# Kernel optimization log

Measured on AMD Instinct MI355X. Metric: run time of the kernel, lower is better.

## Reference

```python
"""Hybrid decoder trunk: DEPTH layers of a single pre-RMSNorm mixer sub-layer with three parallel
causal token-mixer branches (differential attention, forgetting attention, dilated sliding-window
attention). All branches read the same normalised input through ONE combined input projection.
Each branch output is multiplied by a SiLU gate path (Mamba-block style), projected to D_MODEL,
gated per channel by a sigmoid gate computed from the input (Griffin-style merge), summed, and
sent through ONE output projection into a plain residual add. A final RMSNorm closes the trunk.

Inputs:  x (BATCH, SEQ, D_MODEL) float32 plus stacked per-layer parameters.
Output:  (BATCH, SEQ, D_MODEL).
"""
import math
import jax, jax.numpy as jnp
from jax import lax
import numpy as np

D_MODEL = 1024
BATCH = 8
SEQ = 4096
DEPTH = 2

HEAD_DIM = 64
BRANCH_WIDTH = D_MODEL // 2
DIFF_HEADS = BRANCH_WIDTH // (2 * HEAD_DIM)
DIFF_VDIM = 2 * HEAD_DIM
FOX_HEADS = BRANCH_WIDTH // HEAD_DIM
DIL_HEADS = BRANCH_WIDTH // HEAD_DIM
DIL_PATTERNS = ((128, 1), (512, 4), (2048, 16))
N_BRANCHES = 3
Q_BLOCK = 128
RMS_EPS = 1e-6
ALIBI_MAX_EXP = 8.0


_SPLITS = (
    ("diff_q", 2 * DIFF_HEADS * HEAD_DIM), ("diff_k", 2 * DIFF_HEADS * HEAD_DIM),
    ("diff_v", DIFF_HEADS * DIFF_VDIM), ("diff_z", BRANCH_WIDTH),
    ("fox_q", FOX_HEADS * HEAD_DIM), ("fox_k", FOX_HEADS * HEAD_DIM),
    ("fox_v", FOX_HEADS * HEAD_DIM), ("fox_f", FOX_HEADS), ("fox_z", BRANCH_WIDTH),
    ("dil_q", DIL_HEADS * HEAD_DIM), ("dil_k", DIL_HEADS * HEAD_DIM),
    ("dil_v", DIL_HEADS * HEAD_DIM), ("dil_z", BRANCH_WIDTH),
    ("merge_g", N_BRANCHES * D_MODEL),
)
_NAMES = [n for n, _ in _SPLITS]
_OFFSETS = [int(o) for o in np.cumsum([w for _, w in _SPLITS])[:-1]]
IN_WIDTH = int(sum(w for _, w in _SPLITS))


def rmsnorm(x, g):
    xf = x.astype(jnp.float32)
    y = xf * lax.rsqrt(jnp.mean(xf * xf, axis=-1, keepdims=True) + RMS_EPS)
    return (y * g.astype(jnp.float32)).astype(x.dtype)


def alibi_slopes(n_heads):
    return jnp.asarray(np.power(2.0, -ALIBI_MAX_EXP * np.arange(1, n_heads + 1) / n_heads), dtype=jnp.float32)


def causal_sweep(block_fn, seq_len):
    return jnp.concatenate([block_fn(s, s + Q_BLOCK) for s in range(0, seq_len, Q_BLOCK)], axis=1)


def diff_attention(q, k, v, lam, slopes):
    seq_len = q.shape[1]
    scale = HEAD_DIM ** -0.5

    def block(start, end):
        s = jnp.einsum('bqhcd,bkhcd->bhcqk', q[:, start:end], k[:, :end]).astype(jnp.float32) * scale
        dist = (jnp.arange(start, end)[:, None] - jnp.arange(end)[None, :]).astype(jnp.float32)
        s = s - slopes[:, None, None, None] * dist
        s = jnp.where(dist >= 0, s, -jnp.inf)
        p = jax.nn.softmax(s, axis=-1)
        pd = p[:, :, 0] - lam * p[:, :, 1]
        return jnp.einsum('bhqk,bkhe->bqhe', pd, v[:, :end].astype(jnp.float32))

    return causal_sweep(block, seq_len)


def forgetting_attention(q, k, v, cum_logf):
    seq_len = q.shape[1]
    scale = HEAD_DIM ** -0.5
    c = cum_logf.transpose(0, 2, 1)

    def block(start, end):
        s = jnp.einsum('bqhd,bkhd->bhqk', q[:, start:end], k[:, :end]).astype(jnp.float32) * scale
        s = s + c[:, :, start:end, None] - c[:, :, None, :end]
        causal = jnp.arange(start, end)[:, None] >= jnp.arange(end)[None, :]
        s = jnp.where(causal, s, -jnp.inf)
        p = jax.nn.softmax(s, axis=-1)
        return jnp.einsum('bhqk,bkhd->bqhd', p, v[:, :end].astype(jnp.float32))

    return causal_sweep(block, seq_len)


def dilated_pattern(q, k, v, window, dilation, slopes):
    """Causal sliding window of `window` tokens sampled every `dilation` tokens (plus self).
    Keys are gathered by stride: positions t = m*dilation + r are regrouped by residue r, so the
    pattern is a banded window of window//dilation steps on each residue subsequence.
    Returns unnormalised numerator (B,S,H,hd), row max (B,S,H), softmax denominator (B,S,H)."""
    B, S, H, E = q.shape
    n = S // dilation
    L = window // dilation
    n_pad = -(-n // L) * L
    nb = n_pad // L
    scale = HEAD_DIM ** -0.5

    def to_sub(a):
        a = a.reshape(B, n, dilation, H, E).transpose(0, 2, 3, 1, 4)
        a = jnp.pad(a, ((0, 0), (0, 0), (0, 0), (0, n_pad - n), (0, 0)))
        return a.reshape(B, dilation, H, nb, L, E)

    def with_prev(a):
        prev = jnp.pad(a[:, :, :, :-1], ((0, 0), (0, 0), (0, 0), (1, 0), (0, 0), (0, 0)))
        return jnp.concatenate([prev, a], axis=4)

    qs = to_sub(q)
    kk = with_prev(to_sub(k))
    vv = with_prev(to_sub(v))
    s = jnp.einsum('brhnqe,brhnke->brhnqk', qs, kk).astype(jnp.float32) * scale
    i = jnp.arange(L)[:, None]
    j = jnp.arange(2 * L)[None, :]
    delta = L + i - j
    blk = jnp.arange(nb)[:, None, None]
    valid = (delta >= 0) & (delta <= L) & (blk * L + j - L >= 0)
    s = s - slopes[:, None, None, None] * (dilation * delta).astype(jnp.float32)
    s = jnp.where(valid, s, -jnp.inf)
    m = jnp.max(s, axis=-1, keepdims=True)
    e = jnp.exp(s - m)
    den = jnp.sum(e, axis=-1, keepdims=True)
    num = jnp.einsum('brhnqk,brhnke->brhnqe', e, vv.astype(jnp.float32))

    def from_sub(a):
        F = a.shape[-1]
        a = a.reshape(B, dilation, H, n_pad, F)[:, :, :, :n]
        return a.transpose(0, 3, 1, 2, 4).reshape(B, S, H, F)

    return from_sub(num), from_sub(m)[..., 0], from_sub(den)[..., 0]


def dilated_attention(q, k, v, slopes):
    res = [dilated_pattern(q, k, v, w, d, slopes) for w, d in DIL_PATTERNS]
    mx = jnp.max(jnp.stack([r[1] for r in res], axis=0), axis=0)
    num = sum(jnp.exp(r[1] - mx)[..., None] * r[0] for r in res)
    den = sum(jnp.exp(r[1] - mx) * r[2] for r in res)
    return num / den[..., None]


def setup_inputs(seed: int = 0) -> dict:
    key = jax.random.key(seed)
    ks = jax.random.split(key, 10)
    f32 = jnp.float32
    x = jax.random.normal(ks[0], (BATCH, SEQ, D_MODEL), f32)
    norm_g = 1.0 + 0.05 * jax.random.normal(ks[1], (DEPTH, D_MODEL), f32)
    w_in = jax.random.normal(ks[2], (DEPTH, D_MODEL, IN_WIDTH), f32) * D_MODEL ** -0.5
    fox_fb = jax.random.uniform(ks[3], (DEPTH, FOX_HEADS), f32, minval=1.0, maxval=4.0)
    diff_lam = 0.1 * jax.random.normal(ks[4], (DEPTH, 4, HEAD_DIM), f32)
    diff_norm_g = 1.0 + 0.05 * jax.random.normal(ks[5], (DEPTH, DIFF_HEADS * DIFF_VDIM), f32)
    w_branch = jax.random.normal(ks[6], (DEPTH, N_BRANCHES, BRANCH_WIDTH, D_MODEL), f32) * BRANCH_WIDTH ** -0.5
    w_out = jax.random.normal(ks[7], (DEPTH, D_MODEL, D_MODEL), f32) * D_MODEL ** -0.5
    final_g = 1.0 + 0.05 * jax.random.normal(ks[8], (D_MODEL,), f32)
    return {"x": x, "norm_g": norm_g, "w_in": w_in, "fox_fb": fox_fb, "diff_lam": diff_lam,
            "diff_norm_g": diff_norm_g, "w_branch": w_branch, "w_out": w_out, "final_g": final_g}


def reference(x, norm_g, w_in, fox_fb, diff_lam, diff_norm_g, w_branch, w_out, final_g):
    B, S, _ = x.shape
    diff_slopes = alibi_slopes(DIFF_HEADS)
    dil_slopes = alibi_slopes(DIL_HEADS)
    for l in range(DEPTH):
        h = rmsnorm(x, norm_g[l])
        proj = h @ w_in[l]
        p = dict(zip(_NAMES, jnp.split(proj, _OFFSETS, axis=-1)))

        lam_init = 0.8 - 0.6 * math.exp(-0.3 * l)
        dl = diff_lam[l].astype(jnp.float32)
        lam = jnp.exp(jnp.sum(dl[0] * dl[1])) - jnp.exp(jnp.sum(dl[2] * dl[3])) + lam_init
        qa = p["diff_q"].reshape(B, S, DIFF_HEADS, 2, HEAD_DIM)
        ka = p["diff_k"].reshape(B, S, DIFF_HEADS, 2, HEAD_DIM)
        va = p["diff_v"].reshape(B, S, DIFF_HEADS, DIFF_VDIM)
        oa = diff_attention(qa, ka, va, lam, diff_slopes)
        oa = rmsnorm(oa, diff_norm_g[l].reshape(DIFF_HEADS, DIFF_VDIM)) * (1.0 - lam_init)
        ya = oa.reshape(B, S, BRANCH_WIDTH).astype(x.dtype) * jax.nn.silu(p["diff_z"])

        logf = jax.nn.log_sigmoid(p["fox_f"].astype(jnp.float32) + fox_fb[l].astype(jnp.float32))
        cum_logf = jnp.cumsum(logf, axis=1)
        qb = p["fox_q"].reshape(B, S, FOX_HEADS, HEAD_DIM)
        kb = p["fox_k"].reshape(B, S, FOX_HEADS, HEAD_DIM)
        vb = p["fox_v"].reshape(B, S, FOX_HEADS, HEAD_DIM)
        ob = forgetting_attention(qb, kb, vb, cum_logf)
        yb = ob.reshape(B, S, BRANCH_WIDTH).astype(x.dtype) * jax.nn.silu(p["fox_z"])

        qc = p["dil_q"].reshape(B, S, DIL_HEADS, HEAD_DIM)
        kc = p["dil_k"].reshape(B, S, DIL_HEADS, HEAD_DIM)
        vc = p["dil_v"].reshape(B, S, DIL_HEADS, HEAD_DIM)
        oc = dilated_attention(qc, kc, vc, dil_slopes)
        yc = oc.reshape(B, S, BRANCH_WIDTH).astype(x.dtype) * jax.nn.silu(p["dil_z"])

        y = jnp.stack([ya, yb, yc], axis=2)
        gates = jax.nn.sigmoid(p["merge_g"]).reshape(B, S, N_BRANCHES, D_MODEL)
        branch = jnp.einsum('bsne,nef->bsnf', y, w_branch[l])
        merged = jnp.sum(gates * branch, axis=2)
        x = x + merged @ w_out[l]
    return rmsnorm(x, final_g)
```

## Files before the change

### kernel.hip

```cpp
#include <hip/hip_runtime.h>
#include <cstdio>
#include <cstdint>

constexpr int NB = 8, SEQ = 4096, DM = 1024, MTOK = NB * SEQ, NLAYER = 2, INW = 9224, BW = 512;
constexpr float LOG2E = 1.4426950408889634f;
constexpr float QSCALE = 0.125f * LOG2E;
constexpr float RMS_EPS = 1e-6f;
constexpr size_t MiB = 1u << 20;
constexpr size_t WS_CTL = 0;
constexpr size_t WS_ALIBI = 512 * 1024;
constexpr size_t WS_W = 1 * MiB, W_LAYER = 23 * MiB;
constexpr size_t W_QKV = 0, W_ZG = 9 * MiB, W_B = 18 * MiB, W_O = 21 * MiB;
constexpr size_t WS_LOGF = 47 * MiB, WS_CL2 = 48 * MiB, WS_LSE = 49 * MiB;
constexpr size_t WS_XN = 52 * MiB;
constexpr size_t WS_QKV = 116 * MiB, QKV_BUF = 32 * MiB;
constexpr size_t WS_GATES = WS_QKV + 3 * QKV_BUF;
constexpr size_t WS_DILO = 404 * MiB;
constexpr size_t WS_END = 500 * MiB;
constexpr size_t CTL_ZERO_BYTES = 65536;
constexpr int CW_BAR = 4096;
constexpr int CW_QUEUE = 64;
constexpr int CW_LAM = 256;
namespace pg8 {
#define PG8_LAS __attribute__((address_space(3)))
typedef unsigned short bf16_t;
typedef short bf16x8 __attribute__((ext_vector_type(8)));
typedef float f32x4 __attribute__((ext_vector_type(4)));
typedef unsigned u32x4 __attribute__((ext_vector_type(4)));
constexpr int BM = 256, BK = 64, HALF = 128, HTB = HALF * BK * 2  , STAGE_BYTES = 8 * HTB, NXCD = 8, WGM = 8;

__host__ __device__ __forceinline__ int lds_byte(int r, int c) { const int st = (r >> 4) * 2 + (c >> 5), rr = r & 15, cc = c & 31, ob = rr * 64 + cc * 2; return st * 1024 + (ob ^ (((ob >> 9) & 1) << 5)); }
__host__ __device__ __forceinline__ void stage_rc(int b, int& R, int& C) { const int st = b / 1024, sb = b % 1024, swz = sb ^ (((sb >> 9) & 1) << 5); R = (st >> 1) * 16 + swz / 64; C = (st & 1) * 32 + (swz % 64) / 2; }
__host__ __device__ __forceinline__ int perm32(int rho) { const int n = rho >> 4, i = rho & 15; return 8 * (i >> 2) + 4 * n + (i & 3); }

struct Unit { int pm, pn; };
struct Gemm { const bf16_t* A; const bf16_t* Bt; int M, N, K; };

struct StaticOrder {
    int nM, nN, nwg, G, c;
    __host__ __device__ void init(int M, int N, int G_, int c_) { nM = M / BM; nN = N / BM; nwg = nM * nN; G = G_; c = c_; }
    __host__ __device__ bool next(int i, Unit& u) const {
        const long L = (long)i * G + c; if (L >= nwg) return false;
        int wgid = (int)L; { const int q = nwg / NXCD, r = nwg % NXCD, xcd = wgid % NXCD, off = wgid / NXCD; wgid = (xcd < r ? xcd * (q + 1) : r * (q + 1) + (xcd - r) * q) + off; }
        const int nig = WGM * nN, gid = wgid / nig, fm = gid * WGM, gsz = (nM - fm) < WGM ? (nM - fm) : WGM;
        u.pm = fm + ((wgid % nig) % gsz); u.pn = (wgid % nig) / gsz; return true;
    }
    __device__ __forceinline__ void a_ready(const Unit&) const {}
    __device__ __forceinline__ void done(const Unit&) const {}
};

__device__ __forceinline__ unsigned cvt_pk_bf16(float lo, float hi) { typedef float f32x2_t __attribute__((ext_vector_type(2))); typedef __bf16 bf16x2_t __attribute__((ext_vector_type(2)));
    f32x2_t v = {lo, hi}; bf16x2_t b = __builtin_convertvector(v, bf16x2_t); return __builtin_bit_cast(unsigned, b); }
__device__ __forceinline__ void unpack8(const u32x4 w, float (&f)[8]) {
    f[0] = __uint_as_float(w.x << 16); f[1] = __uint_as_float(w.x & 0xffff0000u); f[2] = __uint_as_float(w.y << 16); f[3] = __uint_as_float(w.y & 0xffff0000u);
    f[4] = __uint_as_float(w.z << 16); f[5] = __uint_as_float(w.z & 0xffff0000u); f[6] = __uint_as_float(w.w << 16); f[7] = __uint_as_float(w.w & 0xffff0000u); }
__device__ __forceinline__ u32x4 pack8(const float (&f)[8]) { u32x4 w; w.x = cvt_pk_bf16(f[0], f[1]); w.y = cvt_pk_bf16(f[2], f[3]); w.z = cvt_pk_bf16(f[4], f[5]); w.w = cvt_pk_bf16(f[6], f[7]); return w; }
__device__ __forceinline__ float sigmoid_f(float x) { return __builtin_amdgcn_rcpf(1.f + __builtin_amdgcn_exp2f(-x * LOG2E)); }

struct EpiQKV {
    static constexpr bool PERM = true, AFTER_DRAIN = false;
    bf16_t* base;
    __device__ __forceinline__ void operator()(const f32x4 (&acc)[2][2][4][2], const Unit& u, int wr, int wc, int fr, int fq) const {
        const int row0 = u.pm * BM + wr * 64 + fr;
        bf16_t* b = base + (size_t)(u.pn >> 1) * ((size_t)MTOK * 512);
        const float sc = u.pn < 6 ? QSCALE : 1.f;
        const int col0 = (u.pn & 1) * 256 + wc * 32 + 8 * fq;
#pragma unroll
        for (int ai = 0; ai < 2; ++ai)
#pragma unroll
            for (int m = 0; m < 4; ++m) { bf16_t* rowp = b + (size_t)(row0 + ai * HALF + m * 16) * 512 + col0;
#pragma unroll
                for (int bj = 0; bj < 2; ++bj) { f32x4 v0 = acc[ai][bj][m][0], v1 = acc[ai][bj][m][1]; asm volatile("" : "+v"(v0), "+v"(v1)); v0 = v0 * sc; v1 = v1 * sc;
                    float f[8] = {v0[0], v0[1], v0[2], v0[3], v1[0], v1[1], v1[2], v1[3]};
                    *(u32x4*)(rowp + bj * HALF) = pack8(f); }
                asm volatile("" ::: "memory"); }
    }
};

struct EpiZG {
    static constexpr bool PERM = true, AFTER_DRAIN = false;
    bf16_t* qkv; bf16_t* gates; const bf16_t* dilo; const float* lse;
    __device__ __forceinline__ void operator()(const f32x4 (&acc)[2][2][4][2], const Unit& u, int wr, int wc, int fr, int fq) const {
        const int row0 = u.pm * BM + wr * 64 + fr;
        if (u.pn < 4) {
            bf16_t* yb = qkv + (size_t)(u.pn >> 1) * ((size_t)MTOK * 512);
            const unsigned off0 = (unsigned)row0 * 512u + (unsigned)((u.pn & 1) * 256 + wc * 32 + 8 * fq);
#pragma unroll
            for (int ai = 0; ai < 2; ++ai) {
                u32x4 ov[4][2];
#pragma unroll
                for (int m = 0; m < 4; ++m)
#pragma unroll
                    for (int bj = 0; bj < 2; ++bj) ov[m][bj] = *(const u32x4*)(yb + off0 + (unsigned)((ai * HALF + m * 16) * 512 + bj * HALF));
                asm volatile("" ::: "memory");
#pragma unroll
                for (int m = 0; m < 4; ++m) {
#pragma unroll
                    for (int bj = 0; bj < 2; ++bj) { const unsigned off = off0 + (unsigned)((ai * HALF + m * 16) * 512 + bj * HALF); float o[8];
                        unpack8(ov[m][bj], o);
                        const f32x4 z0 = acc[ai][bj][m][0], z1 = acc[ai][bj][m][1];
                        f32x4 e0 = z0 * (-LOG2E), e1 = z1 * (-LOG2E); asm volatile("" : "+v"(e0), "+v"(e1));
#pragma unroll
                        for (int i = 0; i < 4; ++i) { e0[i] = __builtin_amdgcn_exp2f(e0[i]); e1[i] = __builtin_amdgcn_exp2f(e1[i]); }
                        e0 = e0 + 1.f; e1 = e1 + 1.f; asm volatile("" : "+v"(e0), "+v"(e1));
#pragma unroll
                        for (int i = 0; i < 4; ++i) { e0[i] = __builtin_amdgcn_rcpf(e0[i]); e1[i] = __builtin_amdgcn_rcpf(e1[i]); }
                        const f32x4 o0 = {o[0], o[1], o[2], o[3]}, o1 = {o[4], o[5], o[6], o[7]};
                        const f32x4 y0 = (o0 * z0) * e0, y1 = (o1 * z1) * e1;
                        const float y[8] = {y0[0], y0[1], y0[2], y0[3], y1[0], y1[1], y1[2], y1[3]};
                        *(u32x4*)(yb + off) = pack8(y); }
                    asm volatile("" ::: "memory"); } }
        } else if (u.pn < 6) {
            bf16_t* yb = qkv + (size_t)2 * ((size_t)MTOK * 512);
            const unsigned off0 = (unsigned)row0 * 512u + (unsigned)((u.pn & 1) * 256 + wc * 32 + 8 * fq);
            const int hd0 = (u.pn & 1) * 4 + (wc >> 1);
#pragma unroll
            for (int ai = 0; ai < 2; ++ai)
#pragma unroll
                for (int m = 0; m < 4; ++m) {
                    u32x4 dv[2][3]; float lv[2][3]; const int rr = ai * HALF + m * 16;
#pragma unroll
                    for (int bj = 0; bj < 2; ++bj) { const unsigned off = off0 + (unsigned)(rr * 512 + bj * HALF);
#pragma unroll
                        for (int p = 0; p < 3; ++p) { dv[bj][p] = *(const u32x4*)(dilo + (size_t)p * ((size_t)MTOK * 512) + off); lv[bj][p] = lse[((size_t)p * MTOK + (size_t)(row0 + rr)) * 8 + hd0 + 2 * bj]; } }
                    asm volatile("" ::: "memory");
#pragma unroll
                    for (int bj = 0; bj < 2; ++bj) { const unsigned off = off0 + (unsigned)(rr * 512 + bj * HALF);
                        const float l0 = lv[bj][0], l1 = lv[bj][1], l2 = lv[bj][2]; const float mx = fmaxf(fmaxf(l0, l1), l2);
                        float w0 = __builtin_amdgcn_exp2f(l0 - mx), w1 = __builtin_amdgcn_exp2f(l1 - mx), w2 = __builtin_amdgcn_exp2f(l2 - mx);
                        const float inv = 1.f / (w0 + w1 + w2); w0 *= inv; w1 *= inv; w2 *= inv;
                        float a0[8], a1[8], a2[8]; unpack8(dv[bj][0], a0); unpack8(dv[bj][1], a1); unpack8(dv[bj][2], a2);
                        const f32x4 z0 = acc[ai][bj][m][0], z1 = acc[ai][bj][m][1];
                        f32x4 e0 = z0 * (-LOG2E), e1 = z1 * (-LOG2E); asm volatile("" : "+v"(e0), "+v"(e1));
#pragma unroll
                        for (int i = 0; i < 4; ++i) { e0[i] = __builtin_amdgcn_exp2f(e0[i]); e1[i] = __builtin_amdgcn_exp2f(e1[i]); }
                        e0 = e0 + 1.f; e1 = e1 + 1.f; asm volatile("" : "+v"(e0), "+v"(e1));
#pragma unroll
                        for (int i = 0; i < 4; ++i) { e0[i] = __builtin_amdgcn_rcpf(e0[i]); e1[i] = __builtin_amdgcn_rcpf(e1[i]); }
                        const f32x4 o0 = (f32x4){a0[0], a0[1], a0[2], a0[3]} * w0 + (f32x4){a1[0], a1[1], a1[2], a1[3]} * w1 + (f32x4){a2[0], a2[1], a2[2], a2[3]} * w2;
                        const f32x4 o1 = (f32x4){a0[4], a0[5], a0[6], a0[7]} * w0 + (f32x4){a1[4], a1[5], a1[6], a1[7]} * w1 + (f32x4){a2[4], a2[5], a2[6], a2[7]} * w2;
                        const f32x4 y0 = (o0 * z0) * e0, y1 = (o1 * z1) * e1;
                        const float y[8] = {y0[0], y0[1], y0[2], y0[3], y1[0], y1[1], y1[2], y1[3]};
                        *(u32x4*)(yb + off) = pack8(y); }
                    asm volatile("" ::: "memory"); }
        } else {
            const unsigned off0 = (unsigned)row0 * 3072u + (unsigned)((u.pn - 6) * 256 + wc * 32 + 8 * fq);
#pragma unroll
            for (int ai = 0; ai < 2; ++ai)
#pragma unroll
                for (int m = 0; m < 4; ++m) {
#pragma unroll
                    for (int bj = 0; bj < 2; ++bj) { const unsigned off = off0 + (unsigned)((ai * HALF + m * 16) * 3072 + bj * HALF);
                        f32x4 e0 = acc[ai][bj][m][0] * (-LOG2E), e1 = acc[ai][bj][m][1] * (-LOG2E); asm volatile("" : "+v"(e0), "+v"(e1));
#pragma unroll
                        for (int i = 0; i < 4; ++i) { e0[i] = __builtin_amdgcn_exp2f(e0[i]); e1[i] = __builtin_amdgcn_exp2f(e1[i]); }
                        e0 = e0 + 1.f; e1 = e1 + 1.f; asm volatile("" : "+v"(e0), "+v"(e1));
                        float g[8] = {__builtin_amdgcn_rcpf(e0[0]), __builtin_amdgcn_rcpf(e0[1]), __builtin_amdgcn_rcpf(e0[2]), __builtin_amdgcn_rcpf(e0[3]), __builtin_amdgcn_rcpf(e1[0]), __builtin_amdgcn_rcpf(e1[1]), __builtin_amdgcn_rcpf(e1[2]), __builtin_amdgcn_rcpf(e1[3])};
                        *(u32x4*)(gates + off) = pack8(g); }
                    asm volatile("" ::: "memory"); }
        }
    }
};

template <int NBR> struct EpiBranch {
    static constexpr bool PERM = true, AFTER_DRAIN = false;
    const bf16_t* gates; bf16_t* merged;
    __device__ __forceinline__ void operator()(const f32x4 (&acc)[2][2][4][2], const Unit& u, int wr, int wc, int fr, int fq) const {
        const int row0 = u.pm * BM + wr * 64 + fr; const int col0 = u.pn * BM + wc * 32 + 8 * fq;
#pragma unroll
        for (int ai = 0; ai < 2; ++ai) {
            u32x4 gv[4][2], mv[4][2];
#pragma unroll
            for (int m = 0; m < 4; ++m)
#pragma unroll
                for (int bj = 0; bj < 2; ++bj) { const int row = row0 + ai * HALF + m * 16, col = col0 + bj * HALF;
                    gv[m][bj] = *(const u32x4*)(gates + (size_t)row * 3072 + NBR * 1024 + col);
                    if (NBR > 0) mv[m][bj] = *(const u32x4*)(merged + (size_t)row * 1024 + col); }
            asm volatile("" ::: "memory");
#pragma unroll
            for (int m = 0; m < 4; ++m) { const int row = row0 + ai * HALF + m * 16;
#pragma unroll
                for (int bj = 0; bj < 2; ++bj) { const int col = col0 + bj * HALF;
                    float g[8]; unpack8(gv[m][bj], g);
                    f32x4 v0 = acc[ai][bj][m][0], v1 = acc[ai][bj][m][1]; asm volatile("" : "+v"(v0), "+v"(v1));
                    float r[8] = {g[0] * v0[0], g[1] * v0[1], g[2] * v0[2], g[3] * v0[3], g[4] * v1[0], g[5] * v1[1], g[6] * v1[2], g[7] * v1[3]};
                    bf16_t* mp = merged + (size_t)row * 1024 + col;
                    if (NBR > 0) { float old[8]; unpack8(mv[m][bj], old);
#pragma unroll
                        for (int i = 0; i < 8; ++i) r[i] += old[i]; }
                    *(u32x4*)mp = pack8(r); }
                asm volatile("" ::: "memory"); } }
    }
};

struct EpiOut {
    static constexpr bool PERM = false, AFTER_DRAIN = false;
    const float* xin; float* xout;
    __device__ __forceinline__ void operator()(const f32x4 (&acc)[2][2][4][2], const Unit& u, int wr, int wc, int fr, int fq) const {
        const int row0 = u.pm * BM + wr * 64 + fr; const int col0 = u.pn * BM + wc * 32 + 4 * fq;
#pragma unroll
        for (int ai = 0; ai < 2; ++ai) {
            f32x4 xv[4][2][2];
#pragma unroll
            for (int m = 0; m < 4; ++m)
#pragma unroll
                for (int bj = 0; bj < 2; ++bj)
#pragma unroll
                    for (int n = 0; n < 2; ++n) xv[m][bj][n] = *(const f32x4*)(xin + (size_t)(row0 + ai * HALF + m * 16) * 1024 + col0 + bj * HALF + n * 16);
            asm volatile("" ::: "memory");
#pragma unroll
            for (int m = 0; m < 4; ++m) { const size_t off = (size_t)(row0 + ai * HALF + m * 16) * 1024 + col0;
#pragma unroll
                for (int bj = 0; bj < 2; ++bj)
#pragma unroll
                    for (int n = 0; n < 2; ++n) { const size_t o2 = off + bj * HALF + n * 16; *(f32x4*)(xout + o2) = xv[m][bj][n] + acc[ai][bj][m][n]; }
                asm volatile("" ::: "memory"); } }
    }
};


template <class Epi, class Sched, bool ALIGN_EPI = false, bool SP2 = false>
__device__ __forceinline__ void gemm_phase(PG8_LAS unsigned char* lds, const Gemm g, const Sched& S, const Epi& E) {
    int tid_l = threadIdx.x; asm volatile("" : "+v"(tid_l));
    const int tid = tid_l, wid = __builtin_amdgcn_readfirstlane(tid >> 6), lane = tid & 63, wr = wid >> 2, wc = wid & 3, fr = lane & 15, fq = lane >> 4;
    const int K = g.K, nt = K / BK;
    unsigned voffA[2], voffB[2];
#pragma unroll
    for (int i = 0; i < 2; ++i) { int R, C; stage_rc(tid * 16 + i * 8192, R, C); const int Rb = Epi::PERM ? ((R & ~31) + perm32(R & 31)) : R;
        voffA[i] = (unsigned)(R * K + C) * 2u; voffB[i] = (unsigned)(Rb * K + C) * 2u; }
    const size_t kstep = (size_t)(BK * 2);
    const size_t hstep = (size_t)HALF * K * 2;
    const size_t tstep = 2 * hstep;
    const unsigned ldsw = (unsigned)wid * 1024u;
    const int aoff = lds_byte(wr * 64 + fr, fq * 8), boff = lds_byte(wc * 32 + fr, fq * 8);
#define PG8_SA(b, h) (((b) * 2 + (h)) * HTB)
#define PG8_SB(b, h) ((4 + (b) * 2 + (h)) * HTB)
#define PG8_STAGE(bufoff, gbase, voff) do { _Pragma("unroll") for (int _i = 0; _i < 2; ++_i) \
        __builtin_amdgcn_global_load_lds((const unsigned*)((const char*)(gbase) + (voff)[_i]), (PG8_LAS unsigned*)(lds + (bufoff) + ldsw + _i * 8192), 16, 0, 0); } while (0)
#define PG8_LDA(dst, b, h) do { _Pragma("unroll") for (int m = 0; m < 4; ++m) _Pragma("unroll") for (int k = 0; k < 2; ++k) dst[m][k] = *(const PG8_LAS bf16x8*)(lds + PG8_SA(b, h) + aoff + m * 2048 + k * 1024); } while (0)
#define PG8_LDB(dst, b, h) do { _Pragma("unroll") for (int n = 0; n < 2; ++n) _Pragma("unroll") for (int k = 0; k < 2; ++k) dst[n][k] = *(const PG8_LAS bf16x8*)(lds + PG8_SB(b, h) + boff + n * 2048 + k * 1024); } while (0)
#define PG8_MMA(ai, bj, At, Bt) do { __builtin_amdgcn_s_setprio(1); _Pragma("unroll") for (int m = 0; m < 4; ++m) _Pragma("unroll") for (int n = 0; n < 2; ++n) _Pragma("unroll") for (int k = 0; k < 2; ++k) \
        acc[ai][bj][m][n] = __builtin_amdgcn_mfma_f32_16x16x32_bf16(Bt[n][k], At[m][k], acc[ai][bj][m][n], 0, 0, 0); __builtin_amdgcn_s_setprio(0); } while (0)
#define PG8_WAIT_V(n) asm volatile("s_waitcnt vmcnt(" #n ")" ::: "memory")
#define PG8_WAIT_L(n) asm volatile("s_waitcnt lgkmcnt(" #n ")" ::: "memory")
#define PG8_BAR __builtin_amdgcn_s_barrier()
#define PG8_SCHED __builtin_amdgcn_sched_barrier(0)
    Unit cur, nxt; int ui = 0;
    if (!S.next(0, cur)) return;
    f32x4 acc[2][2][4][2];
#pragma unroll
    for (int a = 0; a < 2; ++a)
#pragma unroll
        for (int b = 0; b < 2; ++b)
#pragma unroll
            for (int m = 0; m < 4; ++m)
#pragma unroll
                for (int n = 0; n < 2; ++n) acc[a][b][m][n] = (f32x4){0.f, 0.f, 0.f, 0.f};
    bf16x8 At[4][2], B0[2][2], B1[2][2];
    const char* cA = (const char*)g.A + (size_t)cur.pm * tstep; const char* cB = (const char*)g.Bt + (size_t)cur.pn * tstep;
    S.a_ready(cur);
    if constexpr (SP2) {
        PG8_STAGE(PG8_SB(0, 0), cB, voffB); PG8_STAGE(PG8_SB(0, 1), cB + hstep, voffB); PG8_STAGE(PG8_SA(0, 0), cA, voffA); PG8_STAGE(PG8_SA(0, 1), cA + hstep, voffA);
        if (wr == 1) PG8_BAR;
        PG8_WAIT_V(2); PG8_BAR;
        PG8_STAGE(PG8_SB(1, 0), cB + kstep, voffB); PG8_STAGE(PG8_SA(1, 0), cA + kstep, voffA); PG8_STAGE(PG8_SB(1, 1), cB + hstep + kstep, voffB);
        PG8_WAIT_V(6); PG8_BAR;
    } else {
        PG8_STAGE(PG8_SB(0, 0), cB, voffB); PG8_STAGE(PG8_SA(0, 0), cA, voffA); PG8_STAGE(PG8_SB(0, 1), cB + hstep, voffB); PG8_STAGE(PG8_SA(0, 1), cA + hstep, voffA);
        if (wr == 1) PG8_BAR;
        PG8_WAIT_V(4); PG8_BAR;
        PG8_STAGE(PG8_SB(1, 0), cB + kstep, voffB); PG8_STAGE(PG8_SA(1, 0), cA + kstep, voffA); PG8_STAGE(PG8_SB(1, 1), cB + hstep + kstep, voffB);
        PG8_WAIT_V(6); PG8_BAR;
    }
    for (;;) {
        const bool has_next = S.next(ui + 1, nxt);
        const char* nA = has_next ? (const char*)g.A + (size_t)nxt.pm * tstep : cA; const char* nB = has_next ? (const char*)g.Bt + (size_t)nxt.pn * tstep : cB;
        for (int t = 0; t < nt; t += 2) {
            const bool last = (t == nt - 2);
            const char* a1 = cA + (size_t)(t + 1) * kstep;
            const char* a2 = last ? nA : cA + (size_t)(t + 2) * kstep; const char* b2 = last ? nB : cB + (size_t)(t + 2) * kstep;
            const char* a3 = a2 + kstep; const char* b3 = b2 + kstep;
            if (last && has_next) S.a_ready(nxt);
            if constexpr (SP2) {
            PG8_LDB(B0, 0, 0); PG8_LDB(B1, 0, 1); PG8_SCHED; PG8_LDA(At, 0, 0); PG8_STAGE(PG8_SA(1, 1), a1 + hstep, voffA);
            PG8_WAIT_V(8); PG8_WAIT_L(0); PG8_BAR; PG8_MMA(0, 0, At, B0); PG8_MMA(0, 1, At, B1); PG8_BAR; PG8_SCHED;
            PG8_LDA(At, 0, 1); PG8_STAGE(PG8_SB(0, 0), b2, voffB); PG8_STAGE(PG8_SB(0, 1), b2 + hstep, voffB); PG8_STAGE(PG8_SA(0, 0), a2, voffA);
            PG8_WAIT_V(8); PG8_WAIT_L(0); PG8_BAR; PG8_MMA(1, 0, At, B0); PG8_MMA(1, 1, At, B1); PG8_BAR; PG8_SCHED;
            PG8_LDB(B0, 1, 0); PG8_LDB(B1, 1, 1); PG8_SCHED; PG8_LDA(At, 1, 0); PG8_STAGE(PG8_SA(0, 1), a2 + hstep, voffA);
            PG8_WAIT_V(8); PG8_WAIT_L(0); PG8_BAR; PG8_MMA(0, 0, At, B0); PG8_MMA(0, 1, At, B1); PG8_BAR; PG8_SCHED;
            PG8_LDA(At, 1, 1); PG8_STAGE(PG8_SB(1, 0), b3, voffB); PG8_STAGE(PG8_SB(1, 1), b3 + hstep, voffB); PG8_STAGE(PG8_SA(1, 0), a3, voffA);
            PG8_WAIT_V(8); PG8_WAIT_L(0); PG8_BAR; PG8_MMA(1, 0, At, B0); PG8_MMA(1, 1, At, B1); PG8_BAR; PG8_SCHED;
            } else {
            PG8_LDB(B0, 0, 0); PG8_SCHED; PG8_LDA(At, 0, 0); PG8_STAGE(PG8_SA(1, 1), a1 + hstep, voffA);
            PG8_WAIT_L(8); PG8_BAR; PG8_WAIT_L(0); PG8_MMA(0, 0, At, B0); PG8_BAR; PG8_SCHED;
            PG8_LDB(B1, 0, 1); PG8_STAGE(PG8_SB(0, 0), b2, voffB);
            PG8_BAR; PG8_WAIT_L(0); PG8_MMA(0, 1, At, B1); PG8_BAR;
            PG8_LDA(At, 0, 1); PG8_STAGE(PG8_SA(0, 0), a2, voffA);
            PG8_BAR; PG8_WAIT_L(0); PG8_MMA(1, 0, At, B0); PG8_BAR; PG8_SCHED;
            PG8_STAGE(PG8_SB(0, 1), b2 + hstep, voffB);
            PG8_WAIT_V(6); PG8_BAR; PG8_MMA(1, 1, At, B1); PG8_BAR;
            PG8_LDB(B0, 1, 0); PG8_SCHED; PG8_LDA(At, 1, 0); PG8_STAGE(PG8_SA(0, 1), a2 + hstep, voffA);
            PG8_WAIT_L(8); PG8_BAR; PG8_WAIT_L(0); PG8_MMA(0, 0, At, B0); PG8_BAR; PG8_SCHED;
            PG8_LDB(B1, 1, 1); PG8_STAGE(PG8_SB(1, 0), b3, voffB);
            PG8_BAR; PG8_WAIT_L(0); PG8_MMA(0, 1, At, B1); PG8_BAR;
            PG8_LDA(At, 1, 1); PG8_STAGE(PG8_SA(1, 0), a3, voffA);
            PG8_BAR; PG8_WAIT_L(0); PG8_MMA(1, 0, At, B0); PG8_BAR; PG8_SCHED;
            PG8_STAGE(PG8_SB(1, 1), b3 + hstep, voffB);
            PG8_WAIT_V(6); PG8_BAR; PG8_MMA(1, 1, At, B1); PG8_BAR;
            }
        }
        if constexpr (ALIGN_EPI) { if (wr == 0) PG8_BAR; }
        if constexpr (!Epi::AFTER_DRAIN) { E(acc, cur, wr, wc, fr, fq); S.done(cur); }
        if (!has_next) break;
#pragma unroll
        for (int a = 0; a < 2; ++a)
#pragma unroll
            for (int b = 0; b < 2; ++b)
#pragma unroll
                for (int m = 0; m < 4; ++m)
#pragma unroll
                    for (int n = 0; n < 2; ++n) acc[a][b][m][n] = (f32x4){0.f, 0.f, 0.f, 0.f};
        cur = nxt; cA = nA; cB = nB; ++ui;
        if constexpr (ALIGN_EPI) { if (wr == 1) PG8_BAR; }
    }
    PG8_WAIT_V(0);
    if constexpr (!ALIGN_EPI) { if (wr == 0) PG8_BAR; }
    PG8_BAR;
    if constexpr (Epi::AFTER_DRAIN) { E.fused(acc, cur, wr, wc, fr, fq, lds, wid, lane); S.done(cur); }
#undef PG8_SA
#undef PG8_SB
#undef PG8_STAGE
#undef PG8_LDA
#undef PG8_LDB
#undef PG8_MMA
#undef PG8_WAIT_V
#undef PG8_WAIT_L
#undef PG8_BAR
#undef PG8_SCHED
}
}

namespace att {
#define LAS __attribute__((address_space(3)))
typedef unsigned short bf16_t;
typedef short bf16x8 __attribute__((ext_vector_type(8)));
typedef short s16x4 __attribute__((ext_vector_type(4)));
typedef short v4i16_t __attribute__((ext_vector_type(4)));
typedef float f32x16 __attribute__((ext_vector_type(16)));
typedef float f32x4 __attribute__((ext_vector_type(4)));
typedef unsigned u32x4 __attribute__((ext_vector_type(4)));
typedef unsigned u32x2 __attribute__((ext_vector_type(2)));
constexpr int L_K = 0, L_V = 16384, L_B = 49152, L_MISC = 49152 + 512;
constexpr float ATT_THR = 64.f;
constexpr int L2_K = 0, L2_V = 32768;
constexpr int L_OA = 65536;
constexpr int ATT_LDS_BYTES = L_OA + 65536;

__device__ __forceinline__ int crow(int r, int hi) { return (r & 3) + 8 * (r >> 2) + 4 * hi; }
__device__ __forceinline__ unsigned cvtpk(float lo, float hi) { typedef float f32x2_t __attribute__((ext_vector_type(2))); typedef __bf16 bf16x2_t __attribute__((ext_vector_type(2)));
    f32x2_t v = {lo, hi}; bf16x2_t b = __builtin_convertvector(v, bf16x2_t); return __builtin_bit_cast(unsigned, b); }
__device__ __forceinline__ s16x4 vtr(const LAS char* p) { return __builtin_bit_cast(s16x4, __builtin_amdgcn_ds_read_tr16_b64_v4i16((LAS v4i16_t*)p)); }
typedef float f32x8_t __attribute__((ext_vector_type(8))); typedef float f32x4_t __attribute__((ext_vector_type(4))); typedef float f32x2_t __attribute__((ext_vector_type(2)));
__device__ __forceinline__ float hsum16(const f32x16 s) {
    const f32x8_t a = __builtin_shufflevector(s, s, 0, 1, 2, 3, 4, 5, 6, 7) + __builtin_shufflevector(s, s, 8, 9, 10, 11, 12, 13, 14, 15);
    const f32x4_t b = __builtin_shufflevector(a, a, 0, 1, 2, 3) + __builtin_shufflevector(a, a, 4, 5, 6, 7);
    const f32x2_t c = __builtin_shufflevector(b, b, 0, 1) + __builtin_shufflevector(b, b, 2, 3);
    return c[0] + c[1]; }
__device__ __forceinline__ float half_max(float v) { auto rr = __builtin_amdgcn_permlane32_swap(__float_as_uint(v), __float_as_uint(v), false, false); return fmaxf(__uint_as_float(rr[0]), __uint_as_float(rr[1])); }
__device__ __forceinline__ float half_sum(float v) { auto rr = __builtin_amdgcn_permlane32_swap(__float_as_uint(v), __float_as_uint(v), false, false); return __uint_as_float(rr[0]) + __uint_as_float(rr[1]); }
#define MFMA32(a, b, c) __builtin_amdgcn_mfma_f32_32x32x16_bf16(a, b, c, 0, 0, 0)

struct PassArgs {
    const bf16_t* q;
    const bf16_t* k;
    const bf16_t* v;
    long kpitch;
    const float* kbias;
    float qbias;
    float slope2;
    int q0;
};

template <int DV, int MODE>
__device__ __forceinline__ void attn_pass(LAS char* lds, const PassArgs& a, f32x16 (&o)[DV / 32], float& m_out, float& l_out, const int tid) {
    const int lane = tid & 63, r32 = lane & 31, hi = lane >> 5;
    const int w = __builtin_amdgcn_readfirstlane(tid >> 6);
    const int qw0 = a.q0 + 32 * w, myq = qw0 + r32;
    const int t_begin = (MODE == 2 && a.q0 >= 256) ? ((a.q0 - 128) >> 6) : 0;
    const int t_end = (a.q0 + 256) >> 6;
    const int tw_hi = (qw0 + 31) >> 6;
    const int tw_lo = (MODE == 2 && qw0 > 128) ? ((qw0 - 128) >> 6) : 0;
    bf16x8 qf[4];
#pragma unroll
    for (int d0 = 0; d0 < 4; ++d0) qf[d0] = *(const bf16x8*)(a.q + d0 * 16 + hi * 8);
#pragma unroll
    for (int i = 0; i < DV / 32; ++i)
#pragma unroll
        for (int g = 0; g < 16; ++g) o[i][g] = 0.f;
    float m = -1e30f, l = 0.f;
    f32x16 kc;
#pragma unroll
    for (int g = 0; g < 16; ++g) kc[g] = (MODE == 1) ? 0.f : a.slope2 * (float)((g & 3) + 8 * (g >> 2) + 4 * hi);
    const bf16_t* ksrc = a.k + (long)lane * a.kpitch + 8 * w;
    const bf16_t* vsrc = a.v + (long)(16 * (w & 3) + (lane >> 2)) * a.kpitch + 32 * (w >> 2) + 8 * (lane & 3);
    const long tstride = 64 * a.kpitch;
#define ATT_ISSUE(t, buf) do { \
        __builtin_amdgcn_global_load_lds((const unsigned*)(ksrc + (long)(t) * tstride), (LAS unsigned*)(lds + L_K + (buf) * 8192 + w * 1024), 16, 0, 0); \
        __builtin_amdgcn_global_load_lds((const unsigned*)(vsrc + (long)(t) * tstride), (LAS unsigned*)(lds + L_V + (buf) * 16384 + w * 1024), 16, 0, 0); \
        if (DV == 128) __builtin_amdgcn_global_load_lds((const unsigned*)(vsrc + (long)(t) * tstride + 64), (LAS unsigned*)(lds + L_V + (buf) * 16384 + (w + 8) * 1024), 16, 0, 0); \
        if (MODE == 1) { if (w == 0) __builtin_amdgcn_global_load_lds((const unsigned*)(a.kbias + (t) * 64 + lane), (LAS unsigned*)(lds + L_B + (buf) * 256), 4, 0, 0); } \
    } while (0)
    ATT_ISSUE(t_begin, 0);
    __syncthreads();
    const int vlane = ((lane >> 4) & 1) * 32 + (lane & 3) * 8 + (4 * hi + ((lane & 15) >> 2)) * 64;
    for (int t = t_begin; t < t_end; ++t) {
        const int buf = (t - t_begin) & 1;
        if (t + 1 < t_end) ATT_ISSUE(t + 1, buf ^ 1);
        if (t >= tw_lo && t <= tw_hi) {
            const LAS char* kb = lds + L_K + buf * 8192 + hi * 1024 + r32 * 16;
            f32x16 p0, p1;
#pragma unroll
            for (int d0 = 0; d0 < 4; ++d0) {
                const bf16x8 k0 = *(const LAS bf16x8*)(kb + d0 * 2048), k1 = *(const LAS bf16x8*)(kb + d0 * 2048 + 512);
                if (d0 == 0) { p0 = MFMA32(k0, qf[0], kc); p1 = MFMA32(k1, qf[0], kc); }
                else { p0 = MFMA32(k0, qf[d0], p0); p1 = MFMA32(k1, qf[d0], p1); }
            }
            __builtin_amdgcn_sched_barrier(0);
            float base, c32 = 0.f;
            if (MODE == 1) {
                const LAS char* bb = lds + L_B + buf * 256 + hi * 16;
#pragma unroll
                for (int gq = 0; gq < 4; ++gq) {
                    const f32x4 c0 = *(const LAS f32x4*)(bb + gq * 32), c1 = *(const LAS f32x4*)(bb + 128 + gq * 32);
#pragma unroll
                    for (int j = 0; j < 4; ++j) { p0[4 * gq + j] -= c0[j]; p1[4 * gq + j] -= c1[j]; }
                }
                base = a.qbias;
            } else {
                base = a.slope2 * (float)(64 * t - myq); c32 = 32.f * a.slope2;
            }
            const bool bnd = (64 * t + 63 > qw0) || (MODE == 2 && 64 * t < qw0 + 31 - 128);
            if (bnd) {
                const int dq = myq - 64 * t - 4 * hi;
#pragma unroll
                for (int g = 0; g < 16; ++g) {
                    const int cg = (g & 3) + 8 * (g >> 2);
                    const bool v0 = MODE == 2 ? ((unsigned)(dq - cg) <= 128u) : (cg <= dq);
                    const bool v1 = MODE == 2 ? ((unsigned)(dq - cg - 32) <= 128u) : (cg + 32 <= dq);
                    p0[g] = v0 ? p0[g] : -INFINITY; p1[g] = v1 ? p1[g] : -INFINITY;
                }
            }
            float mx0 = p0[0], mx1 = p1[0];
#pragma unroll
            for (int g = 1; g < 16; ++g) { mx0 = fmaxf(mx0, p0[g]); mx1 = fmaxf(mx1, p1[g]); }
            float mx = half_max(fmaxf(mx0, mx1 + c32));
            const float mt_ = mx + base; const float mnew = (mt_ > m + ATT_THR) ? mt_ : m;
            const float alpha = __builtin_amdgcn_exp2f(m - mnew);
            const float mb = mnew - base, mb1 = mb - c32;
            { float nmb = -mb, nmb1 = -mb1; asm volatile("" : "+v"(nmb), "+v"(nmb1)); p0 = p0 + nmb; p1 = p1 + nmb1; }
#pragma unroll
            for (int g = 0; g < 16; ++g) { p0[g] = __builtin_amdgcn_exp2f(p0[g]); p1[g] = __builtin_amdgcn_exp2f(p1[g]); }
            const float ps = hsum16(p0 + p1);
            l = l * alpha + ps;
            if (__any(mnew > m)) {
#pragma unroll
                for (int i = 0; i < DV / 32; ++i)
#pragma unroll
                    for (int g = 0; g < 16; ++g) o[i][g] *= alpha;
            }
            m = mnew;
            u32x4 pw[4];
#pragma unroll
            for (int j = 0; j < 4; ++j) { pw[0][j] = cvtpk(p0[2 * j], p0[2 * j + 1]); pw[1][j] = cvtpk(p0[8 + 2 * j], p0[9 + 2 * j]); pw[2][j] = cvtpk(p1[2 * j], p1[2 * j + 1]); pw[3][j] = cvtpk(p1[8 + 2 * j], p1[9 + 2 * j]); }
            __builtin_amdgcn_sched_barrier(0);
            const LAS char* vb = lds + L_V + buf * 16384 + vlane;
            s16x4 lo_[2][DV / 32], hh_[2][DV / 32];
#pragma unroll
            for (int i = 0; i < DV / 32; ++i) { lo_[0][i] = vtr(vb + i * 4096); hh_[0][i] = vtr(vb + i * 4096 + 512); }
#pragma unroll
            for (int ks = 0; ks < 4; ++ks) {
                if (ks + 1 < 4) {
#pragma unroll
                    for (int i = 0; i < DV / 32; ++i) { lo_[(ks + 1) & 1][i] = vtr(vb + i * 4096 + (ks + 1) * 1024); hh_[(ks + 1) & 1][i] = vtr(vb + i * 4096 + (ks + 1) * 1024 + 512); }
                }
#pragma unroll
                for (int i = 0; i < DV / 32; ++i) { const s16x4 lo = lo_[ks & 1][i], hh = hh_[ks & 1][i]; const bf16x8 vf = (bf16x8){lo[0], lo[1], lo[2], lo[3], hh[0], hh[1], hh[2], hh[3]};
                    o[i] = MFMA32(vf, __builtin_bit_cast(bf16x8, pw[ks]), o[i]); }
                __builtin_amdgcn_sched_barrier(0);
            }
        }
        __syncthreads();
    }
#undef ATT_ISSUE
    m_out = m; l_out = l;
}


__device__ __forceinline__ void diff_unit(LAS char* lds, int b, int h, int qb, bf16_t* DQ, const bf16_t* DK, const bf16_t* DVb, float lam, float post, const float* gn) {
    int tid = threadIdx.x; asm volatile("" : "+v"(tid));
    const int lane = tid & 63, r32 = lane & 31, hi = lane >> 5;
    const int w = __builtin_amdgcn_readfirstlane(tid >> 6);
    const int q0 = qb * 256, myq = q0 + 32 * w + r32;
    const size_t tok0 = (size_t)b * SEQ;
    PassArgs a; a.kpitch = 512; a.kbias = nullptr; a.qbias = 0.f; a.q0 = q0;
    a.slope2 = __builtin_amdgcn_exp2f(-2.f * (float)(h + 1)) * LOG2E;
    a.q = DQ + (tok0 + myq) * 512 + (2 * h) * 64; a.k = DK + tok0 * 512 + (2 * h) * 64; a.v = DVb + tok0 * 512 + h * 128;
    f32x16 ob[4]; float m, l;
    LAS u32x4* oas = (LAS u32x4*)(lds + L_OA + w * 8192) + lane;
    attn_pass<128, 0>(lds, a, ob, m, l, tid);
    { const float inv = 1.f / half_sum(l);
#pragma unroll
      for (int i = 0; i < 4; ++i)
#pragma unroll
          for (int jj = 0; jj < 2; ++jj) { u32x4 wv;
#pragma unroll
              for (int j = 0; j < 4; ++j) wv[j] = cvtpk(ob[i][8 * jj + 2 * j] * inv, ob[i][8 * jj + 2 * j + 1] * inv);
              oas[(i * 2 + jj) * 64] = wv; } }
    a.q += 64; a.k += 64;
    attn_pass<128, 0>(lds, a, ob, m, l, tid);
    { const float f = lam / half_sum(l); float ss = 0.f;
#pragma unroll
      for (int i = 0; i < 4; ++i)
#pragma unroll
          for (int jj = 0; jj < 2; ++jj) { const u32x4 wv = oas[(i * 2 + jj) * 64];
#pragma unroll
              for (int j = 0; j < 4; ++j) { const float a0 = __uint_as_float(wv[j] << 16), a1 = __uint_as_float(wv[j] & 0xffff0000u); const int g = 8 * jj + 2 * j;
                  ob[i][g] = a0 - f * ob[i][g]; ob[i][g + 1] = a1 - f * ob[i][g + 1]; ss += ob[i][g] * ob[i][g] + ob[i][g + 1] * ob[i][g + 1]; } }
      ss = half_sum(ss);
      const float rr = post / sqrtf(ss * (1.f / 128.f) + RMS_EPS);
      bf16_t* orow = DQ + (tok0 + myq) * 512 + h * 128;
#pragma unroll
      for (int i = 0; i < 4; ++i)
#pragma unroll
          for (int gq = 0; gq < 4; ++gq) { const int dv0 = 32 * i + 8 * gq + 4 * hi; const f32x4 g4 = *(const f32x4*)(gn + dv0);
              u32x2 wv; wv.x = cvtpk(ob[i][4 * gq] * rr * g4[0], ob[i][4 * gq + 1] * rr * g4[1]); wv.y = cvtpk(ob[i][4 * gq + 2] * rr * g4[2], ob[i][4 * gq + 3] * rr * g4[3]);
              *(u32x2*)(orow + dv0) = wv; } }
}

__device__ __forceinline__ void store_o64(bf16_t* orow, const f32x16 (&o)[2], float inv, int hi) {
#pragma unroll
    for (int i = 0; i < 2; ++i)
#pragma unroll
        for (int gq = 0; gq < 4; ++gq) { const int dv0 = 32 * i + 8 * gq + 4 * hi;
            u32x2 wv; wv.x = cvtpk(o[i][4 * gq] * inv, o[i][4 * gq + 1] * inv); wv.y = cvtpk(o[i][4 * gq + 2] * inv, o[i][4 * gq + 3] * inv);
            *(u32x2*)(orow + dv0) = wv; }
}

__device__ __forceinline__ void fox_unit(LAS char* lds, int b, int h, int qb, bf16_t* FQ, const bf16_t* FK, const bf16_t* FV, const float* cl2) {
    int tid = threadIdx.x; asm volatile("" : "+v"(tid));
    const int lane = tid & 63, r32 = lane & 31, hi = lane >> 5;
    const int w = __builtin_amdgcn_readfirstlane(tid >> 6);
    const int q0 = qb * 256, myq = q0 + 32 * w + r32;
    const size_t tok0 = (size_t)b * SEQ;
    PassArgs a; a.kpitch = 512; a.kbias = cl2; a.qbias = cl2[myq]; a.slope2 = 0.f; a.q0 = q0;
    a.q = FQ + (tok0 + myq) * 512 + h * 64; a.k = FK + tok0 * 512 + h * 64; a.v = FV + tok0 * 512 + h * 64;
    f32x16 o[2]; float m, l;
    attn_pass<64, 1>(lds, a, o, m, l, tid);
    store_o64(FQ + (tok0 + myq) * 512 + h * 64, o, 1.f / half_sum(l), hi);
}

__device__ __forceinline__ void dil_pass2h(LAS char* lds, const PassArgs& a, f32x16 (&o)[2], float& m_out, float& l_out, const int tid) {
    const int lane = tid & 63, r32 = lane & 31, hi = lane >> 5;
    const int w = __builtin_amdgcn_readfirstlane(tid >> 6);
    const int wq = (w & 1) | ((w >> 2) << 1), hs = (w >> 1) & 1;
    const int qw0 = a.q0 + 32 * wq, myq = qw0 + r32;
    const int t_begin = a.q0 >= 128 ? ((a.q0 - 128) >> 6) : 0;
    const int t_end = (a.q0 + 128) >> 6;
    const int tw_hi = (qw0 + 31) >> 6;
    const int tw_lo = qw0 > 128 ? ((qw0 - 128) >> 6) : 0;
    bf16x8 qf[4];
#pragma unroll
    for (int d0 = 0; d0 < 4; ++d0) qf[d0] = *(const bf16x8*)(a.q + d0 * 16 + hi * 8);
#pragma unroll
    for (int i = 0; i < 2; ++i)
#pragma unroll
        for (int g = 0; g < 16; ++g) o[i][g] = 0.f;
    float m = -1e30f, l = 0.f;
    f32x16 kc;
#pragma unroll
    for (int g = 0; g < 16; ++g) kc[g] = a.slope2 * (float)((g & 3) + 8 * (g >> 2) + 4 * hi);
    const bf16_t* ksrc = a.k + (long)lane * a.kpitch + 8 * w;
    const bf16_t* vsrc = a.v + (long)(16 * (w & 3) + (lane >> 2)) * a.kpitch + 32 * (w >> 2) + 8 * (lane & 3);
    const long tstride = 64 * a.kpitch;
#define D2_ISSUE(t, buf) do { \
        __builtin_amdgcn_global_load_lds((const unsigned*)(ksrc + (long)(t) * tstride), (LAS unsigned*)(lds + L2_K + (buf) * 16384 + w * 1024), 16, 0, 0); \
        __builtin_amdgcn_global_load_lds((const unsigned*)(ksrc + (long)(t) * tstride + 64), (LAS unsigned*)(lds + L2_K + (buf) * 16384 + 8192 + w * 1024), 16, 0, 0); \
        __builtin_amdgcn_global_load_lds((const unsigned*)(vsrc + (long)(t) * tstride), (LAS unsigned*)(lds + L2_V + (buf) * 16384 + w * 1024), 16, 0, 0); \
        __builtin_amdgcn_global_load_lds((const unsigned*)(vsrc + (long)(t) * tstride + 64), (LAS unsigned*)(lds + L2_V + (buf) * 16384 + (w + 8) * 1024), 16, 0, 0); \
    } while (0)
    D2_ISSUE(t_begin, 0);
    __syncthreads();
    const int vlane = ((lane >> 4) & 1) * 32 + (lane & 3) * 8 + (4 * hi + ((lane & 15) >> 2)) * 64;
    for (int t = t_begin; t < t_end; ++t) {
        const int buf = (t - t_begin) & 1;
        if (t + 1 < t_end) D2_ISSUE(t + 1, buf ^ 1);
        if (t >= tw_lo && t <= tw_hi) {
            const LAS char* kb = lds + L2_K + buf * 16384 + hs * 8192 + hi * 1024 + r32 * 16;
            f32x16 p0, p1;
#pragma unroll
            for (int d0 = 0; d0 < 4; ++d0) {
                const bf16x8 k0 = *(const LAS bf16x8*)(kb + d0 * 2048), k1 = *(const LAS bf16x8*)(kb + d0 * 2048 + 512);
                if (d0 == 0) { p0 = MFMA32(k0, qf[0], kc); p1 = MFMA32(k1, qf[0], kc); }
                else { p0 = MFMA32(k0, qf[d0], p0); p1 = MFMA32(k1, qf[d0], p1); }
            }
            __builtin_amdgcn_sched_barrier(0);
            const float base = a.slope2 * (float)(64 * t - myq), c32 = 32.f * a.slope2;
            const bool bnd = (64 * t + 63 > qw0) || (64 * t < qw0 + 31 - 128);
            if (bnd) {
                const int dq = myq - 64 * t - 4 * hi;
#pragma unroll
                for (int g = 0; g < 16; ++g) {
                    const int cg = (g & 3) + 8 * (g >> 2);
                    const bool v0 = (unsigned)(dq - cg) <= 128u, v1 = (unsigned)(dq - cg - 32) <= 128u;
                    p0[g] = v0 ? p0[g] : -INFINITY; p1[g] = v1 ? p1[g] : -INFINITY;
                }
            }
            float mx0 = p0[0], mx1 = p1[0];
#pragma unroll
            for (int g = 1; g < 16; ++g) { mx0 = fmaxf(mx0, p0[g]); mx1 = fmaxf(mx1, p1[g]); }
            const float mx = half_max(fmaxf(mx0, mx1 + c32));
            const float mt_ = mx + base; const float mnew = (mt_ > m + ATT_THR) ? mt_ : m;
            const float alpha = __builtin_amdgcn_exp2f(m - mnew);
            const float mb = mnew - base, mb1 = mb - c32;
            { float nmb = -mb, nmb1 = -mb1; asm volatile("" : "+v"(nmb), "+v"(nmb1)); p0 = p0 + nmb; p1 = p1 + nmb1; }
#pragma unroll
            for (int g = 0; g < 16; ++g) { p0[g] = __builtin_amdgcn_exp2f(p0[g]); p1[g] = __builtin_amdgcn_exp2f(p1[g]); }
            const float ps = hsum16(p0 + p1);
            l = l * alpha + ps;
            if (__any(mnew > m)) {
#pragma unroll
                for (int i = 0; i < 2; ++i)
#pragma unroll
                    for (int g = 0; g < 16; ++g) o[i][g] *= alpha;
            }
            m = mnew;
            u32x4 pw[4];
#pragma unroll
            for (int j = 0; j < 4; ++j) { pw[0][j] = cvtpk(p0[2 * j], p0[2 * j + 1]); pw[1][j] = cvtpk(p0[8 + 2 * j], p0[9 + 2 * j]); pw[2][j] = cvtpk(p1[2 * j], p1[2 * j + 1]); pw[3][j] = cvtpk(p1[8 + 2 * j], p1[9 + 2 * j]); }
            __builtin_amdgcn_sched_barrier(0);
            const LAS char* vb = lds + L2_V + buf * 16384 + hs * 8192 + vlane;
#pragma unroll
            for (int ks = 0; ks < 4; ++ks)
#pragma unroll
                for (int i = 0; i < 2; ++i) {
                    const s16x4 lo = vtr(vb + i * 4096 + ks * 1024), hh = vtr(vb + i * 4096 + ks * 1024 + 512);
                    const bf16x8 vf = (bf16x8){lo[0], lo[1], lo[2], lo[3], hh[0], hh[1], hh[2], hh[3]};
                    o[i] = MFMA32(vf, __builtin_bit_cast(bf16x8, pw[ks]), o[i]);
                }
        }
        __syncthreads();
    }
#undef D2_ISSUE
    m_out = m; l_out = l;
}
__device__ __forceinline__ void dil_unit(LAS char* lds, int p, int b, int hp, int r, int blk, const bf16_t* CQ, const bf16_t* CK, const bf16_t* CV, bf16_t* dilo, float* lse) {
    int tid = threadIdx.x; asm volatile("" : "+v"(tid));
    const int lane = tid & 63, r32 = lane & 31, hi = lane >> 5;
    const int w = __builtin_amdgcn_readfirstlane(tid >> 6);
    const int d = 1 << (2 * p), h = 2 * hp + ((w >> 1) & 1);
    const int q0 = blk * 128, myq = q0 + 32 * ((w & 1) | ((w >> 2) << 1)) + r32;
    const size_t tok0 = (size_t)b * SEQ, tok = tok0 + (size_t)myq * d + r;
    PassArgs a; a.kpitch = 512L * d; a.kbias = nullptr; a.qbias = 0.f; a.q0 = q0;
    a.slope2 = __builtin_amdgcn_exp2f(-(float)(h + 1)) * LOG2E * (float)d;
    a.q = CQ + tok * 512 + h * 64; a.k = CK + (tok0 + r) * 512 + hp * 128; a.v = CV + (tok0 + r) * 512 + hp * 128;
    f32x16 o[2]; float m, l;
    dil_pass2h(lds, a, o, m, l, tid);
    const float lt = half_sum(l);
    store_o64(dilo + ((size_t)p * MTOK + tok) * 512 + h * 64, o, 1.f / lt, hi);
    if (hi == 0) lse[((size_t)p * MTOK + tok) * 8 + h] = m + log2f(lt);
}
constexpr int N_DIFF_UNITS = 512, N_FOX_UNITS = 1024, N_DIL_UNITS = 3072, N_ATT_UNITS = N_DIFF_UNITS + N_FOX_UNITS + N_DIL_UNITS;
#undef LAS
}

namespace af {
#define LAS __attribute__((address_space(3)))
typedef unsigned short bf16_t;
using bf16x8=__attribute__((ext_vector_type(8)))short;
using s16x4=__attribute__((ext_vector_type(4)))short;
using f32x16=__attribute__((ext_vector_type(16)))float;
using f32x4=__attribute__((ext_vector_type(4)))float;
using u32x4=__attribute__((ext_vector_type(4)))unsigned;
constexpr int PITCH=512;
constexpr int NW=8,QBLK=32,QB=QBLK*NW,KVBLK=64;
__device__ __forceinline__ int crow(int r,int hi){return (r&3)+8*(r>>2)+4*hi;}
#define SBAR() __builtin_amdgcn_sched_barrier(0)
__device__ __forceinline__ void cmask(f32x16&p0,f32x16&p1,int jb,int qrel,int hi){
  const float NEG=-INFINITY; int kb=64*jb+4*hi;
  #pragma unroll
  for(int r=0;r<16;++r){int kv=kb+(r&3)+8*(r>>2); if(kv>qrel)p0[r]=NEG; if(kv+32>qrel)p1[r]=NEG;}
}
constexpr int NSLOT=3, SLOTB=8192;
constexpr int LDS_K=0, LDS_V=NSLOT*SLOTB, LDS_WS=2*NSLOT*SLOTB, LDS_BIAS=LDS_WS+NW*64*4, LDS_OST=LDS_BIAS+NW*3*256, LDS_MISC=LDS_OST+2*NW*4096, LDS_BYTES=LDS_MISC+64;
__device__ __forceinline__ void glds16(const void*sbase,unsigned voff,unsigned lds_dst){unsigned keep;
  asm volatile("s_mov_b32 %0, m0\n\ts_mov_b32 m0, %3\n\ts_nop 4\n\tglobal_load_lds_dwordx4 %1, %2\n\ts_mov_b32 m0, %0":"=&s"(keep):"v"(voff),"s"(sbase),"s"(lds_dst):"memory");}
__device__ __forceinline__ void glds4(const void*sbase,unsigned voff,unsigned lds_dst){unsigned keep;
  asm volatile("s_mov_b32 %0, m0\n\ts_mov_b32 m0, %3\n\ts_nop 4\n\tglobal_load_lds_dword %1, %2\n\ts_mov_b32 m0, %0":"=&s"(keep):"v"(voff),"s"(sbase),"s"(lds_dst):"memory");}
__device__ __forceinline__ float max3f(float a,float b,float c){float r;asm("v_max3_f32 %0, %1, %2, %3":"=v"(r):"v"(a),"v"(b),"v"(c));return r;}
__device__ __forceinline__ float max2f(float a,float b){float r;asm("v_max_f32_e32 %0, %1, %2":"=v"(r):"v"(a),"v"(b));return r;}
__device__ __forceinline__ float fadd_s(float a,float b){float r;asm("v_add_f32_e32 %0, %1, %2":"=v"(r):"v"(a),"v"(b));return r;}
__device__ __forceinline__ float fsub_s(float a,float b){float r;asm("v_sub_f32_e32 %0, %1, %2":"=v"(r):"v"(a),"v"(b));return r;}
typedef float f32x2_t __attribute__((ext_vector_type(2))); typedef __bf16 bf16x2_t __attribute__((ext_vector_type(2)));
__device__ __forceinline__ unsigned cvtpk_s(float lo,float hi){f32x2_t v={lo,hi};bf16x2_t b=__builtin_convertvector(v,bf16x2_t);return __builtin_bit_cast(unsigned,b);}
#define WAIT_BAR(N) asm volatile("s_waitcnt vmcnt(" #N ") lgkmcnt(0)\n\ts_barrier":::"memory")
typedef LAS const char* lds_cptr;
typedef short v4i16_t __attribute__((ext_vector_type(4)));
__device__ __forceinline__ void qkt(f32x16&p0,f32x16&p1,lds_cptr Kslot,const bf16x8*qr,int r32,int hi){
  const lds_cptr kb=Kslot+hi*1024+r32*16;
  #pragma unroll
  for(int d0=0;d0<4;++d0){
    const bf16x8 b0=*(const LAS bf16x8*)(kb+d0*2048);
    const bf16x8 b1=*(const LAS bf16x8*)(kb+d0*2048+512);
    p0=__builtin_amdgcn_mfma_f32_32x32x16_bf16(b0,qr[d0],p0,0,0,0);p1=__builtin_amdgcn_mfma_f32_32x32x16_bf16(b1,qr[d0],p1,0,0,0);}
}
__device__ __forceinline__ void kload8(bf16x8*kf,lds_cptr kp){
  kf[0]=*(const LAS bf16x8*)(kp);      kf[1]=*(const LAS bf16x8*)(kp+512);
  kf[2]=*(const LAS bf16x8*)(kp+2048); kf[3]=*(const LAS bf16x8*)(kp+2560);
  kf[4]=*(const LAS bf16x8*)(kp+4096); kf[5]=*(const LAS bf16x8*)(kp+4608);
  kf[6]=*(const LAS bf16x8*)(kp+6144); kf[7]=*(const LAS bf16x8*)(kp+6656);
}
__device__ __forceinline__ void kload2(bf16x8*kf,lds_cptr kp,int j){ kf[2*j]=*(const LAS bf16x8*)(kp+j*2048); kf[2*j+1]=*(const LAS bf16x8*)(kp+j*2048+512); }
__device__ __forceinline__ s16x4 vtr(lds_cptr p){ return __builtin_bit_cast(s16x4,__builtin_amdgcn_ds_read_tr16_b64_v4i16((LAS v4i16_t*)p)); }
__device__ __forceinline__ float rowmax(const f32x16&p0,const f32x16&p1){
  float a=max3f(p0[0],p0[1],p1[0]),b=max3f(p0[2],p0[3],p1[1]);a=max3f(a,p1[2],p1[3]);
  #pragma unroll
  for(int r=4;r<16;r+=4){a=max3f(a,p0[r],p0[r+1]);b=max3f(b,p0[r+2],p0[r+3]);a=max3f(a,p1[r],p1[r+1]);b=max3f(b,p1[r+2],p1[r+3]);}
  const float m=max2f(a,b);
  auto rr=__builtin_amdgcn_permlane32_swap(__float_as_uint(m),__float_as_uint(m),false,false);
  return max2f(__uint_as_float(rr[0]),__uint_as_float(rr[1]));
}
__device__ __forceinline__ void pv(f32x16*o,int vb,bf16x8 pa0,bf16x8 pa1,bf16x8 pa2,bf16x8 pa3){
  #pragma unroll
  for(int d0=0;d0<2;++d0){s16x4 lo[4],hi[4];
    #pragma unroll
    for(int ks=0;ks<4;++ks){
      asm volatile("ds_read_b64_tr_b16 %0,%1 offset:%c2":"=&v"(lo[ks]):"v"(vb),"i"(d0*4096+ks*1024):"memory");
      asm volatile("ds_read_b64_tr_b16 %0,%1 offset:%c2":"=&v"(hi[ks]):"v"(vb),"i"(d0*4096+ks*1024+512):"memory");}
    asm volatile("s_waitcnt lgkmcnt(0)":::"memory");SBAR();
    #define PK(k) (bf16x8){lo[k][0],lo[k][1],lo[k][2],lo[k][3],hi[k][0],hi[k][1],hi[k][2],hi[k][3]}
    o[d0]=__builtin_amdgcn_mfma_f32_32x32x16_bf16(pa0,PK(0),o[d0],0,0,0);
    o[d0]=__builtin_amdgcn_mfma_f32_32x32x16_bf16(pa1,PK(1),o[d0],0,0,0);
    o[d0]=__builtin_amdgcn_mfma_f32_32x32x16_bf16(pa2,PK(2),o[d0],0,0,0);
    o[d0]=__builtin_amdgcn_mfma_f32_32x32x16_bf16(pa3,PK(3),o[d0],0,0,0);
    #undef PK
  }
}
template<int THRL,int EPI,int STAGE> __device__ __forceinline__ void fast_pass(const bf16_t*Qrows,const bf16_t*Kh,const bf16_t*Vh,const float*kbias,int qb,LAS char*shm,float f,int tid){
  constexpr int stage=STAGE;
  const int lane=tid&63,r32=lane&31,hi=lane>>5; const int wid=__builtin_amdgcn_readfirstlane(tid>>6);
  const int q0=qb*QB;
  const bf16_t*Qw=Qrows+(long)(wid*QBLK)*PITCH;
  const unsigned lds0=(unsigned)(uintptr_t)shm;
  LAS float*wsf=(LAS float*)(shm+LDS_WS)+wid*64;
  const LAS float*bias0=(const LAS float*)(shm+LDS_BIAS+wid*768);
  const unsigned koff=(unsigned)(lane*PITCH+wid*8)*2u;
  const unsigned voff=(unsigned)((16*(wid&3)+(lane>>2))*PITCH+(wid>>2)*32+(lane&3)*8)*2u;
  const unsigned boff=(unsigned)lane*4u;
  const unsigned kdst=lds0+LDS_K+wid*1024, vdst=lds0+LDS_V+wid*1024, bdst=lds0+LDS_BIAS+wid*768;
  #define DMA_K(t,slot) glds16(Kh+(long)(t)*KVBLK*PITCH,koff,(unsigned)__builtin_amdgcn_readfirstlane(kdst+(slot)))
  #define DMA_V(t,slot) glds16(Vh+(long)(t)*KVBLK*PITCH,voff,(unsigned)__builtin_amdgcn_readfirstlane(vdst+(slot)))
  #define DMA_B(t,slot) glds4(kbias+(t)*KVBLK,boff,(unsigned)__builtin_amdgcn_readfirstlane(bdst+((slot)>>5)))
  const int vb0=(int)(lds0+LDS_V)+((lane>>4)&1)*32+(lane&3)*8+(4*hi+((lane&15)>>2))*64;
  const lds_cptr shm3=(lds_cptr)shm; bf16x8 kf[8];
  const lds_cptr kp0=shm3+LDS_K+hi*1024+r32*16; const lds_cptr vp0=shm3+LDS_V+((lane>>4)&1)*32+(lane&3)*8+(4*hi+((lane&15)>>2))*64;
  const int NT=(q0+QB)/KVBLK;
  DMA_K(0,0);DMA_V(0,0);DMA_K(1,SLOTB);DMA_B(0,0);DMA_B(1,SLOTB);
  bf16x8 qr[4];
  #pragma unroll
  for(int d0=0;d0<4;++d0)qr[d0]=*reinterpret_cast<const bf16x8*>(&Qw[(long)r32*PITCH+d0*16+hi*8]);
  float mhat=0.f,l_reg=0.f;f32x16 o[2];o[0]=f32x16{};o[1]=f32x16{};
  const int qrel=wid*QBLK+r32;
  #define CMASK(P0,P1,t) do{int jb_=(t)-(NT-4); if(jb_>=0)cmask(P0,P1,jb_,qrel,hi);}while(0)
  #define NMB(nm0,nm1) do{ const LAS float* bs_=bias0+(sl_cur>>7); const float nmh_=-mhat; \
    _Pragma("unroll") for(int gq=0;gq<4;++gq){ const f32x4 c0_=*(const LAS f32x4*)(bs_+8*gq+4*hi), c1_=*(const LAS f32x4*)(bs_+32+8*gq+4*hi); \
      _Pragma("unroll") for(int j=0;j<4;++j){ nm0[4*gq+j]=nmh_-c0_[j]; nm1[4*gq+j]=nmh_-c1_[j]; } } }while(0)
  bool resc=false;
  #define START(P0,P1) do{ const float rm=rowmax(P0,P1); resc=false; \
    { const float dl=rm; mhat=fadd_s(mhat,dl); \
      _Pragma("unroll") for(int r=0;r<16;++r){P0[r]=fsub_s(P0[r],dl);P1[r]=fsub_s(P1[r],dl);} } \
    _Pragma("unroll") for(int r=0;r<16;++r)P0[r]=__builtin_amdgcn_exp2f(P0[r]); }while(0)
  #define RESC() do{ if(resc){ asm volatile("s_waitcnt lgkmcnt(0)":::"memory"); \
      _Pragma("unroll") for(int d_=0;d_<2;++d_) _Pragma("unroll") for(int r=0;r<16;++r)o[d_][r]*=wsf[crow(r,hi)]; } }while(0)
  f32x16 pA0,pA1,pB0,pB1;
  int sl_prev=0,sl_cur=0,sl_next=SLOTB;
  #define ROT() do{sl_prev=sl_cur;sl_cur=sl_next;sl_next=(sl_next==(NSLOT-1)*SLOTB)?0:sl_next+SLOTB;}while(0)
  DMA_K(2,2*SLOTB);
  WAIT_BAR(3);
  NMB(pA0,pA1);
  qkt(pA0,pA1,shm3+LDS_K,qr,r32,hi);asm volatile("s_nop 15\n\ts_nop 7":"+v"(pA0),"+v"(pA1));CMASK(pA0,pA1,0);
  START(pA0,pA1);
  _Pragma("unroll") for(int r=0;r<16;++r)pA1[r]=__builtin_amdgcn_exp2f(pA1[r]);
  WAIT_BAR(0);
  DMA_K(3,0);DMA_V(1,SLOTB);DMA_B(2,2*SLOTB);
  ROT();
  kload8(kf,kp0+sl_cur);
  WAIT_BAR(3);
  s16x4 vlo[8],vhi[8]; u32x4 pw0,pw1,pw2,pw3;
  #define PKW(P,B) cvtpk_s(P[B],P[B+1])
  #define PAF(k) __builtin_bit_cast(bf16x8,pw##k)
  #define VFR(i) (bf16x8){vlo[i][0],vlo[i][1],vlo[i][2],vlo[i][3],vhi[i][0],vhi[i][1],vhi[i][2],vhi[i][3]}
  #define PIN(x) asm volatile("":"+v"(x))
  #define MX3(a,b,c) __builtin_fmaxf(__builtin_fmaxf((a),(b)),(c))
  #define GAPA(MF,A0,A1,A2,A3,W0,W1,PW) do{ MF; sacc+=A0; sacc+=A1; sacc+=A2; sacc+=A3; PIN(sacc); W0; W1; PIN(PW); SBAR(); }while(0)
  #define EX(v) __builtin_amdgcn_exp2f(v)
  #define GAPB(MF,X,B) do{ MF; X[B]=EX(X[B]); X[B+1]=EX(X[B+1]); X[B+2]=EX(X[B+2]); X[B+3]=EX(X[B+3]); PIN(X); SBAR(); }while(0)
  #define VRD(i) do{ vlo[i]=vtr(vp_+(((i)>>2)*4096+((i)&3)*1024)); vhi[i]=vtr(vp_+(((i)>>2)*4096+((i)&3)*1024+512)); }while(0)
  #define KRD(G,j) do{ if(G){ kload2(kf,kp0+sl_next,j); SBAR(); } }while(0)
  #define STEP(C0,C1,P0,P1,t,GK,GV,GL,GB) do{ NMB(C0,C1); SBAR(); \
    const lds_cptr vp_=vp0+sl_prev; \
    VRD(0); SBAR(); float sacc=(P0[0]+P0[1]); \
    GAPA(C0=__builtin_amdgcn_mfma_f32_32x32x16_bf16(kf[0],qr[0],C0,0,0,0), P0[2],P0[3],P0[4],P0[5],     pw0[0]=PKW(P0,0), pw0[1]=PKW(P0,2), pw0); \
    VRD(4); SBAR(); GAPA(C1=__builtin_amdgcn_mfma_f32_32x32x16_bf16(kf[1],qr[0],C1,0,0,0), P0[6],P0[7],P0[8],P0[9],     pw0[2]=PKW(P0,4), pw0[3]=PKW(P0,6), pw0); \
    VRD(1); SBAR(); GAPA(C0=__builtin_amdgcn_mfma_f32_32x32x16_bf16(kf[2],qr[1],C0,0,0,0),   P0[10],P0[11],P0[12],P0[13], pw1[0]=PKW(P0,8), pw1[1]=PKW(P0,10), pw1); \
    VRD(5); SBAR(); GAPA(C1=__builtin_amdgcn_mfma_f32_32x32x16_bf16(kf[3],qr[1],C1,0,0,0),   P0[14],P0[15],P1[0],P1[1],   pw1[2]=PKW(P0,12),pw1[3]=PKW(P0,14), pw1); \
    VRD(2); SBAR(); GAPA(C0=__builtin_amdgcn_mfma_f32_32x32x16_bf16(kf[4],qr[2],C0,0,0,0),   P1[2],P1[3],P1[4],P1[5],     pw2[0]=PKW(P1,0), pw2[1]=PKW(P1,2), pw2); \
    VRD(6); SBAR(); GAPA(C1=__builtin_amdgcn_mfma_f32_32x32x16_bf16(kf[5],qr[2],C1,0,0,0),   P1[6],P1[7],P1[8],P1[9],     pw2[2]=PKW(P1,4), pw2[3]=PKW(P1,6), pw2); \
    VRD(3); SBAR(); GAPA(C0=__builtin_amdgcn_mfma_f32_32x32x16_bf16(kf[6],qr[3],C0,0,0,0),   P1[10],P1[11],P1[12],P1[13], pw3[0]=PKW(P1,8), pw3[1]=PKW(P1,10), pw3); \
    VRD(7); SBAR(); GAPA(C1=__builtin_amdgcn_mfma_f32_32x32x16_bf16(kf[7],qr[3],C1,0,0,0),   P1[14],P1[15],0.f,0.f,       pw3[2]=PKW(P1,12),pw3[3]=PKW(P1,14), pw3); \
    l_reg+=sacc; \
    if(GK){DMA_K((t)+3,sl_cur);} if(GV){DMA_V((t)+1,sl_next);} if(GB){DMA_B((t)+2,sl_prev);} \
    CMASK(C0,C1,t); \
    { float a=MX3(C0[0],C0[1],C1[0]),b=MX3(C0[2],C0[3],C1[1]); a=MX3(a,C1[2],C1[3]); \
      _Pragma("unroll") for(int r=4;r<16;r+=4){a=MX3(a,C0[r],C0[r+1]);b=MX3(b,C0[r+2],C0[r+3]);a=MX3(a,C1[r],C1[r+1]);b=MX3(b,C1[r+2],C1[r+3]);} \
      float rm=__builtin_fmaxf(a,b); { auto rr=__builtin_amdgcn_permlane32_swap(__float_as_uint(rm),__float_as_uint(rm),false,false); rm=__builtin_fmaxf(__uint_as_float(rr[0]),__uint_as_float(rr[1])); } \
      resc=false; \
      if(__builtin_expect(__any(rm>(float)THRL),0)){ const float dl=__builtin_fmaxf(rm,0.f); mhat+=dl; \
        _Pragma("unroll") for(int r=0;r<16;++r){C0[r]-=dl;C1[r]-=dl;} \
        const float f_=__builtin_amdgcn_exp2f(-dl); l_reg*=f_; if(hi==0)wsf[r32]=f_; resc=true; } } \
    SBAR(); \
    GAPB(o[0]=__builtin_amdgcn_mfma_f32_32x32x16_bf16(PAF(0),VFR(0),o[0],0,0,0), C0,0); \
    GAPB(o[1]=__builtin_amdgcn_mfma_f32_32x32x16_bf16(PAF(0),VFR(4),o[1],0,0,0), C0,4); \
    KRD(GL,0); GAPB(o[0]=__builtin_amdgcn_mfma_f32_32x32x16_bf16(PAF(1),VFR(1),o[0],0,0,0), C0,8); \
    KRD(GL,1); GAPB(o[1]=__builtin_amdgcn_mfma_f32_32x32x16_bf16(PAF(1),VFR(5),o[1],0,0,0), C0,12); \
    KRD(GL,2); GAPB(o[0]=__builtin_amdgcn_mfma_f32_32x32x16_bf16(PAF(2),VFR(2),o[0],0,0,0), C1,0); \
    KRD(GL,3); GAPB(o[1]=__builtin_amdgcn_mfma_f32_32x32x16_bf16(PAF(2),VFR(6),o[1],0,0,0), C1,4); \
    GAPB(o[0]=__builtin_amdgcn_mfma_f32_32x32x16_bf16(PAF(3),VFR(3),o[0],0,0,0), C1,8); \
    GAPB(o[1]=__builtin_amdgcn_mfma_f32_32x32x16_bf16(PAF(3),VFR(7),o[1],0,0,0), C1,12); \
    }while(0)
  int t=1;
  #undef CMASK
  #define CMASK(P0,P1,t) do{}while(0)
  for(;t+5<NT;t+=2){
    STEP(pB0,pB1,pA0,pA1,t,true,true,true,true);     WAIT_BAR(3); RESC(); ROT();
    STEP(pA0,pA1,pB0,pB1,t+1,true,true,true,true);   WAIT_BAR(3); RESC(); ROT();
  }
  #undef CMASK
  #define CMASK(P0,P1,t) do{int jb_=(t)-(NT-4); if(jb_>=0)cmask(P0,P1,jb_,qrel,hi);}while(0)
  #define ENDW(tt) do{ if((tt)+3<NT){WAIT_BAR(3);} else if((tt)+2<NT){WAIT_BAR(2);} else {WAIT_BAR(0);} }while(0)
  for(;t+1<NT;t+=2){
    STEP(pB0,pB1,pA0,pA1,t,(t+3<NT),(t+1<NT),(t+1<NT),(t+2<NT));       ENDW(t);   RESC(); ROT();
    STEP(pA0,pA1,pB0,pB1,t+1,(t+4<NT),(t+2<NT),(t+2<NT),(t+3<NT));     ENDW(t+1); RESC(); ROT();
  }
  STEP(pB0,pB1,pA0,pA1,NT-1,false,false,false,false); RESC();
  { float sacc=pB0[0]+pB0[1]; _Pragma("unroll") for(int r=2;r<16;++r)sacc+=pB0[r]; _Pragma("unroll") for(int r=0;r<16;++r)sacc+=pB1[r]; l_reg+=sacc;
    pw0=(u32x4){PKW(pB0,0),PKW(pB0,2),PKW(pB0,4),PKW(pB0,6)};pw1=(u32x4){PKW(pB0,8),PKW(pB0,10),PKW(pB0,12),PKW(pB0,14)};pw2=(u32x4){PKW(pB1,0),PKW(pB1,2),PKW(pB1,4),PKW(pB1,6)};pw3=(u32x4){PKW(pB1,8),PKW(pB1,10),PKW(pB1,12),PKW(pB1,14)};
    SBAR(); pv(o,vb0+sl_cur,PAF(0),PAF(1),PAF(2),PAF(3)); }
  #undef PKW
  #undef PAF
  #undef VFR
  #undef PIN
  #undef MX3
  #undef GAPA
  #undef GAPB
  #undef EX
  #undef VRD
  #undef KRD
  #undef STEP
  #undef ENDW
  #undef NMB
  {auto rr=__builtin_amdgcn_permlane32_swap(__float_as_uint(l_reg),__float_as_uint(l_reg),false,false);l_reg=__uint_as_float(rr[0])+__uint_as_float(rr[1]);}
  if(hi==0)wsf[32+r32]=l_reg;asm volatile("s_waitcnt lgkmcnt(0)":::"memory");
  float rli[16];
  #pragma unroll
  for(int r=0;r<16;++r)rli[r]=__builtin_amdgcn_rcpf(wsf[32+crow(r,hi)]);
  { LAS bf16_t*stg=(LAS bf16_t*)(shm+LDS_OST+(stage*NW+wid)*4096);
    #pragma unroll
    for(int r=0;r<16;++r){const int orow=crow(r,hi);
      #pragma unroll
      for(int d0=0;d0<2;++d0){ const int idx=orow*64+d0*32+r32; float val=o[d0][r]*rli[r];
        if(EPI==1) val=__uint_as_float(((unsigned)stg[idx])<<16)-f*val;
        stg[idx]=(bf16_t)(cvtpk_s(val,0.f)&0xffffu); } } }
  asm volatile("s_waitcnt lgkmcnt(0)\n\ts_barrier":::"memory");
  #undef DMA_K
  #undef DMA_V
  #undef DMA_B
  #undef CMASK
  #undef START
  #undef RESC
  #undef ROT
}
#undef SBAR
#undef WAIT_BAR

__device__ __forceinline__ void fox_final(LAS char*shm,bf16_t*Qrows,int tid){
  const int lane=tid&63; const int wid=__builtin_amdgcn_readfirstlane(tid>>6);
  const LAS bf16_t*stg=(const LAS bf16_t*)(shm+LDS_OST+wid*4096); bf16_t*Ow=Qrows+(size_t)(wid*QBLK)*PITCH;
  #pragma unroll
  for(int i=0;i<4;++i){const int row=i*8+(lane>>3),ch=lane&7; const u32x4 v=*(const LAS u32x4*)(stg+row*64+ch*8); *(u32x4*)(Ow+(size_t)row*PITCH+ch*8)=v;}
}
__device__ __forceinline__ void diff_final(LAS char*shm,bf16_t*Qrows,float post,const float*gn,int tid){
  const int lane=tid&63; const int wid=__builtin_amdgcn_readfirstlane(tid>>6);
  const int row=lane>>1,hv=lane&1;
  const LAS bf16_t*stg=(const LAS bf16_t*)(shm+LDS_OST+(hv*NW+wid)*4096)+row*64;
  float v[64]; float ss=0.f;
  #pragma unroll
  for(int c=0;c<8;++c){ const u32x4 w=*(const LAS u32x4*)(stg+c*8);
    #pragma unroll
    for(int j=0;j<4;++j){ v[8*c+2*j]=__uint_as_float(w[j]<<16); v[8*c+2*j+1]=__uint_as_float(w[j]&0xffff0000u); ss+=v[8*c+2*j]*v[8*c+2*j]+v[8*c+2*j+1]*v[8*c+2*j+1]; } }
  ss+=__shfl_xor(ss,1);
  const float rr=post/sqrtf(ss*(1.f/128.f)+RMS_EPS);
  bf16_t*orow=Qrows+(size_t)(wid*QBLK+row)*PITCH+hv*64; const float*g=gn+hv*64;
  #pragma unroll
  for(int c=0;c<8;++c){ const f32x4 g0=*(const f32x4*)(g+8*c), g1=*(const f32x4*)(g+8*c+4); u32x4 w;
    w[0]=cvtpk_s(v[8*c]*rr*g0[0],v[8*c+1]*rr*g0[1]); w[1]=cvtpk_s(v[8*c+2]*rr*g0[2],v[8*c+3]*rr*g0[3]); w[2]=cvtpk_s(v[8*c+4]*rr*g1[0],v[8*c+5]*rr*g1[1]); w[3]=cvtpk_s(v[8*c+6]*rr*g1[2],v[8*c+7]*rr*g1[3]);
    *(u32x4*)(orow+8*c)=w; }
}
#undef LAS
}

#define LAS __attribute__((address_space(3)))
typedef unsigned short bf16;
typedef unsigned v4u __attribute__((ext_vector_type(4)));
typedef float f32x4 __attribute__((ext_vector_type(4)));
constexpr int NWAVES = 8;
constexpr int RING_BYTES = 131072;
constexpr int LDSCTL_OFF = RING_BYTES;
constexpr int LDS_BYTES = 139264;
static_assert(att::ATT_LDS_BYTES <= RING_BYTES && af::LDS_BYTES <= RING_BYTES && att::L_B + 512 <= af::LDS_MISC, "attention scratch fits the ring region");

__device__ __forceinline__ unsigned f2bf(float f) { unsigned u = __builtin_bit_cast(unsigned, f); return (u + 0x7fffu + ((u >> 16) & 1u)) >> 16; }
__device__ __forceinline__ unsigned pk2(float lo, float hi) { return f2bf(lo) | (f2bf(hi) << 16); }
__device__ __forceinline__ float wave_sum(float v) {
#pragma unroll
    for (int o = 1; o < 64; o <<= 1) v += __shfl_xor(v, o);
    return v;
}
__device__ __forceinline__ void transpose_item(const float* W, int ldw, int K, bf16* WT, LAS float* scr, int kb, int lane) {
    const int k0 = 64 * kb;
    float t[32];
#pragma unroll
    for (int i = 0; i < 32; ++i) { const int kk = 2 * i + (lane >> 5); t[i] = W[(size_t)(k0 + kk) * ldw + (lane & 31)]; }
    asm volatile("" ::: "memory");
#pragma unroll
    for (int i = 0; i < 32; ++i) { const int kk = 2 * i + (lane >> 5); scr[kk * 33 + (lane & 31)] = t[i]; }
    asm volatile("s_waitcnt lgkmcnt(0)" ::: "memory");
    const int c = lane & 7;
#pragma unroll
    for (int j = 0; j < 4; ++j) { const int n = (lane >> 3) + 8 * j; const LAS float* s = scr + (8 * c) * 33 + n;
        v4u o; o.x = pk2(s[0 * 33], s[1 * 33]); o.y = pk2(s[2 * 33], s[3 * 33]); o.z = pk2(s[4 * 33], s[5 * 33]); o.w = pk2(s[6 * 33], s[7 * 33]);
        *(v4u*)(WT + (size_t)n * K + k0 + 8 * c) = o; }
    asm volatile("s_waitcnt lgkmcnt(0)" ::: "memory");
}
__device__ __forceinline__ int src_col_qkv(int n) { const int s = n >> 9; const int c = s == 0 ? 0 : s == 1 ? 2048 : s == 2 ? 4104 : s == 3 ? 512 : s == 4 ? 1024 : s == 5 ? 2560 : s == 6 ? 3072 : s == 7 ? 4616 : 5128; return c + (n & 511); }
__device__ __forceinline__ int src_col_zg(int n) { if (n >= 1536) return 6152 + (n - 1536); const int s = n >> 9; return (s == 0 ? 1536 : s == 1 ? 3592 : 5640) + (n & 511); }

#define XB_TMO      128
#define XB_XCNT(j)  (256  + 64 * (j))
#define XB_XSUB(j)  (1280 + 64 * (j))
#define XB_XGEN(j)  (2304 + 64 * (j))
#define XB_TOP      3328
#define XB_TOPGEN   3392
#define XCD_BAR_WORDS 3456
#define XB_SPIN_CAP (1u << 24)

__device__ __forceinline__ unsigned xb_ld(unsigned* p)              { return __hip_atomic_load(p, __ATOMIC_RELAXED, __HIP_MEMORY_SCOPE_AGENT); }
__device__ __forceinline__ unsigned xb_add(unsigned* p, unsigned v) { return __hip_atomic_fetch_add(p, v, __ATOMIC_RELAXED, __HIP_MEMORY_SCOPE_AGENT); }
__device__ __forceinline__ unsigned xb_xcc_id() { return (unsigned)__builtin_amdgcn_s_getreg((3 << 11) | 20) & 0xFu; }
#define XB_SPIN(cond, bar) do { unsigned _sp = 0; while (cond) { __builtin_amdgcn_s_sleep(1); \
    if ((++_sp & 255u) == 0u) { if (xb_ld(&(bar)[XB_TMO])) break; if (_sp > XB_SPIN_CAP) { atomicAdd(&(bar)[XB_TMO], 1u); break; } } } } while (0)

struct XcdBarrier {
    unsigned* bar; unsigned x;
    volatile LAS unsigned* st;
};

__device__ __forceinline__ XcdBarrier xcd_barrier_post(unsigned* bar, volatile LAS unsigned* st) {
    XcdBarrier b; b.bar = bar; b.x = xb_xcc_id(); b.st = st;
    if (threadIdx.x == 0) (void)xb_add(&bar[XB_XCNT(b.x)], 1u);
    return b;
}
__device__ __forceinline__ void xcd_barrier_complete(unsigned* bar, unsigned x, unsigned& nloc, unsigned& nx) {
    const unsigned G = gridDim.x * gridDim.y * gridDim.z;
    unsigned sum, cnt, mine, sp = 0u;
    for (;;) {
        sum = 0u; cnt = 0u; mine = 0u;
#pragma unroll
        for (unsigned j = 0; j < 16; ++j) { const unsigned c = xb_ld(&bar[XB_XCNT(j)]); sum += c; cnt += (c > 0u) ? 1u : 0u; mine = (j == x) ? c : mine; }
        if (sum == G) break;
        __builtin_amdgcn_s_sleep(1);
        if ((++sp & 255u) == 0u) { if (xb_ld(&bar[XB_TMO])) break; if (sp > XB_SPIN_CAP) { atomicAdd(&bar[XB_TMO], 1u); break; } }
    }
    nloc = mine > 0u ? mine : 1u; nx = cnt > 0u ? cnt : 1u;
}

__device__ __forceinline__ void xcd_barrier(const XcdBarrier& b) {
    asm volatile("s_waitcnt vmcnt(0)" ::: "memory");
    __syncthreads();
    if (threadIdx.x == 0) {
        unsigned* bar = b.bar;
        __builtin_amdgcn_s_waitcnt(0);
        unsigned nloc = b.st[0], nx = b.st[1];
        if (nloc == 0u) { xcd_barrier_complete(bar, b.x, nloc, nx); b.st[0] = nloc; b.st[1] = nx; }
        const unsigned old = xb_add(&bar[XB_XSUB(b.x)], 1u);
        const unsigned gen = old / nloc;
        if (old + 1u == (gen + 1u) * nloc) {
            __builtin_amdgcn_fence(__ATOMIC_RELEASE, "agent");
            asm volatile("s_waitcnt vmcnt(0)" ::: "memory");
            const unsigned og = xb_add(&bar[XB_TOP], 1u);
            const unsigned tg = og / nx;
            if (og + 1u == (tg + 1u) * nx) xb_add(&bar[XB_TOPGEN], 1u);
            else XB_SPIN(xb_ld(&bar[XB_TOPGEN]) == tg, bar);
            __builtin_amdgcn_fence(__ATOMIC_ACQUIRE, "agent");
            xb_add(&bar[XB_XGEN(b.x)], 1u);
            asm volatile("s_waitcnt vmcnt(0)" ::: "memory");
        } else {
            XB_SPIN(xb_ld(&bar[XB_XGEN(b.x)]) == gen, bar);
            __builtin_amdgcn_fence(__ATOMIC_ACQUIRE, "agent");
            asm volatile("s_waitcnt vmcnt(0)" ::: "memory");
        }
    }
    __syncthreads();
}

struct Args { const float* in[9]; float* out; unsigned char* ws; };
__device__ __forceinline__ void load_args(Args& A) {
    const __attribute__((address_space(4))) Args* ap_ = (const __attribute__((address_space(4))) Args*)__builtin_amdgcn_kernarg_segment_ptr(); asm volatile("" : "+s"(ap_));
#pragma unroll
    for (int i = 0; i < 9; ++i) A.in[i] = ap_->in[i];
    A.out = ap_->out; A.ws = ap_->ws;
}
#define ARGS_FRESH(A) Args A; load_args(A)

__device__ __forceinline__ void phase_weights(LAS unsigned char* lds) {
    int tid = threadIdx.x; asm volatile("" : "+v"(tid)); const int lane = tid & 63, wave = __builtin_amdgcn_readfirstlane(tid >> 6); (void)lane; (void)wave;
    ARGS_FRESH(A);
    LAS float* scr = (LAS float*)(lds + wave * 16384);
    const int gw = blockIdx.x * NWAVES + wave, NGW = gridDim.x * NWAVES;
    for (int i = gw * 64 + lane; i < 4 * SEQ; i += NGW * 64) ((float*)(A.ws + WS_ALIBI))[i] = -__builtin_amdgcn_exp2f(-2.f * (float)((i >> 12) + 1)) * LOG2E * (float)(i & (SEQ - 1));
    constexpr int I_IN = 16 * 144, I_B = 3 * 8 * 32, I_O = 16 * 32, I_LAYER = 2 * I_IN + I_B + I_O;
    for (int it = gw; it < NLAYER * I_LAYER; it += NGW) {
        const int l = it / I_LAYER; int r = it % I_LAYER;
        bf16* wl = (bf16*)(A.ws + WS_W + (size_t)l * W_LAYER);
        const float* w_in = A.in[2] + (size_t)l * DM * INW;
        if (r < I_IN) { const int kb = r / 144, n0 = (r % 144) * 32; transpose_item(w_in + src_col_qkv(n0), INW, 1024, (bf16*)((unsigned char*)wl + W_QKV) + (size_t)n0 * 1024, scr, kb, lane); continue; } r -= I_IN;
        if (r < I_IN) { const int kb = r / 144, n0 = (r % 144) * 32; transpose_item(w_in + src_col_zg(n0), INW, 1024, (bf16*)((unsigned char*)wl + W_ZG) + (size_t)n0 * 1024, scr, kb, lane); continue; } r -= I_IN;
        if (r < I_B) { const int nb = r / 256, rr = r % 256, kb = rr / 32, n0 = (rr % 32) * 32;
            transpose_item(A.in[6] + ((size_t)(l * 3 + nb) * 512) * 1024 + n0, 1024, 512, (bf16*)((unsigned char*)wl + W_B) + ((size_t)nb * 1024 + n0) * 512, scr, kb, lane); continue; } r -= I_B;
        { const int kb = r / 32, n0 = (r % 32) * 32; transpose_item(A.in[7] + (size_t)l * 1024 * 1024 + n0, 1024, 1024, (bf16*)((unsigned char*)wl + W_O) + (size_t)n0 * 1024, scr, kb, lane); }
    }
}

__device__ __forceinline__ void phase_norm(int l, bool first, LAS unsigned char* lds) {
    int tid = threadIdx.x; asm volatile("" : "+v"(tid)); const int lane = tid & 63, wave = __builtin_amdgcn_readfirstlane(tid >> 6); (void)lane; (void)wave;
    ARGS_FRESH(A); asm volatile("" : "+s"(l)); const float* xin = first ? A.in[0] : A.out;
    LAS float* wf = (LAS float*)lds;
    const float* w_in = A.in[2] + (size_t)l * DM * INW;
    for (int idx = tid; idx < 8192; idx += NWAVES * 64) { const int k = idx >> 3, h = idx & 7; wf[h * 1024 + k] = w_in[(size_t)k * INW + 3584 + h]; }
    __syncthreads();
    if (blockIdx.x == 0 && wave == 0) {
        const float* dl = A.in[4] + (size_t)l * 256;
        const float sa = wave_sum(dl[lane] * dl[64 + lane]), sb = wave_sum(dl[128 + lane] * dl[192 + lane]);
        const float lam_init = 0.8f - 0.6f * expf(-0.3f * (float)l);
        if (lane == 0) ((float*)(A.ws + WS_CTL))[CW_LAM + l] = expf(sa) - expf(sb) + lam_init;
    }
    const float* g = A.in[1] + (size_t)l * DM; const float* fb = A.in[3] + l * 8;
    bf16* XN = (bf16*)(A.ws + WS_XN); float* LOGF = (float*)(A.ws + WS_LOGF);
    f32x4 gv[4];
#pragma unroll
    for (int j = 0; j < 4; ++j) gv[j] = *(const f32x4*)(g + 4 * lane + 256 * j);
    f32x4 wr[8][4];
#pragma unroll
    for (int h = 0; h < 8; ++h)
#pragma unroll
        for (int j = 0; j < 4; ++j) wr[h][j] = *(const LAS f32x4*)(wf + h * 1024 + 4 * lane + 256 * j);
    const bool b0 = lane & 1, b1 = lane & 2, b2 = lane & 4;
    const int head = 4 * (lane & 1) + (lane & 2) + ((lane >> 2) & 1);
    const float fbv = fb[head];
    const int gw = blockIdx.x * NWAVES + wave, NGW = gridDim.x * NWAVES;
    auto load_row = [&](f32x4 (&d)[4], int m) { const f32x4* xr = (const f32x4*)(xin + (size_t)m * DM) + lane;
#pragma unroll
        for (int j = 0; j < 4; ++j) d[j] = xr[64 * j]; };
    auto do_row = [&](f32x4 (&v)[4], const int m) {
        float ss = 0.f;
#pragma unroll
        for (int j = 0; j < 4; ++j) ss += (v[j].x * v[j].x + v[j].y * v[j].y) + (v[j].z * v[j].z + v[j].w * v[j].w);
        const float rs = 1.f / sqrtf(wave_sum(ss) * (1.f / DM) + RMS_EPS);
        unsigned long long* o8 = (unsigned long long*)(XN + (size_t)m * DM) + lane;
        typedef float f32x2_n __attribute__((ext_vector_type(2)));
        f32x2_n f2[8];
#pragma unroll
        for (int h = 0; h < 8; ++h) f2[h] = (f32x2_n){0.f, 0.f};
#pragma unroll
        for (int j = 0; j < 4; ++j) { v[j] = v[j] * rs * gv[j];
            o8[64 * j] = (unsigned long long)pg8::cvt_pk_bf16(v[j].x, v[j].y) | ((unsigned long long)pg8::cvt_pk_bf16(v[j].z, v[j].w) << 32);
            const f32x2_n vlo = {v[j].x, v[j].y}, vhi = {v[j].z, v[j].w};
#pragma unroll
            for (int h = 0; h < 8; ++h) { const f32x4 w4 = wr[h][j]; f2[h] += vlo * (f32x2_n){w4.x, w4.y}; f2[h] += vhi * (f32x2_n){w4.z, w4.w}; } }
        float f[8];
#pragma unroll
        for (int h = 0; h < 8; ++h) f[h] = f2[h][0] + f2[h][1];
        float g4[4], g2[2];
#pragma unroll
        for (int i = 0; i < 4; ++i) { const float keep = b0 ? f[4 + i] : f[i], send = b0 ? f[i] : f[4 + i]; g4[i] = keep + __shfl_xor(send, 1); }
#pragma unroll
        for (int i = 0; i < 2; ++i) { const float keep = b1 ? g4[2 + i] : g4[i], send = b1 ? g4[i] : g4[2 + i]; g2[i] = keep + __shfl_xor(send, 2); }
        float fs; { const float keep = b2 ? g2[1] : g2[0], send = b2 ? g2[0] : g2[1]; fs = keep + __shfl_xor(send, 4); }
        fs += __shfl_xor(fs, 8); fs += __shfl_xor(fs, 16); fs += __shfl_xor(fs, 32);
        if (lane < 8) { const float xv = fs + fbv;
            const float ls2 = fminf(xv, 0.f) * LOG2E - __builtin_amdgcn_logf(1.f + __builtin_amdgcn_exp2f(-fabsf(xv) * LOG2E));
            LOGF[((size_t)(m / SEQ) * 8 + head) * SEQ + (m % SEQ)] = ls2; } };
    f32x4 va[4], vb[4];
    if (gw < MTOK) load_row(va, gw);
    if (gw + NGW < MTOK) load_row(vb, gw + NGW);
    for (int m = gw; m < MTOK; m += 2 * NGW) {
        { f32x4 v[4];
#pragma unroll
          for (int j = 0; j < 4; ++j) v[j] = va[j];
          if (m + 2 * NGW < MTOK) load_row(va, m + 2 * NGW);
          asm volatile("" ::: "memory");
          do_row(v, m); }
        if (m + NGW >= MTOK) break;
        { f32x4 v[4];
#pragma unroll
          for (int j = 0; j < 4; ++j) v[j] = vb[j];
          if (m + 3 * NGW < MTOK) load_row(vb, m + 3 * NGW);
          asm volatile("" ::: "memory");
          do_row(v, m + NGW); }
    }
    __syncthreads();
}
__device__ __forceinline__ void phase_cumsum(LAS unsigned char* lds) {
    int tid = threadIdx.x; asm volatile("" : "+v"(tid)); const int lane = tid & 63, wave = __builtin_amdgcn_readfirstlane(tid >> 6);
    if (blockIdx.x >= 64) return;
    ARGS_FRESH(A);
    const int bh = blockIdx.x;
    volatile LAS float* wt = (volatile LAS float*)(lds + LDSCTL_OFF + 64);
    const float* src = (const float*)(A.ws + WS_LOGF) + (size_t)bh * SEQ + 512 * wave + 8 * lane; float* dst = (float*)(A.ws + WS_CL2) + (size_t)bh * SEQ + 512 * wave + 8 * lane;
    f32x4 v0 = ((const f32x4*)src)[0], v1 = ((const f32x4*)src)[1];
    v0.y += v0.x; v0.z += v0.y; v0.w += v0.z; v1.x += v0.w; v1.y += v1.x; v1.z += v1.y; v1.w += v1.z;
    const float tot = v1.w; float inc = tot;
#pragma unroll
    for (int o = 1; o < 64; o <<= 1) { const float t = __shfl_up(inc, o); if (lane >= o) inc += t; }
    if (lane == 63) wt[wave] = inc;
    __syncthreads();
    float run = inc - tot;
#pragma unroll
    for (int w = 0; w < NWAVES - 1; ++w) run += (w < wave) ? wt[w] : 0.f;
    v0 = v0 + run; v1 = v1 + run;
    ((f32x4*)dst)[0] = v0; ((f32x4*)dst)[1] = v1;
}
__device__ __forceinline__ void phase_final() {
    int tid = threadIdx.x; asm volatile("" : "+v"(tid)); const int lane = tid & 63, wave = __builtin_amdgcn_readfirstlane(tid >> 6); (void)lane; (void)wave;
    ARGS_FRESH(A);
    const float* g = A.in[8]; float* X = A.out;
    f32x4 gv[4];
#pragma unroll
    for (int j = 0; j < 4; ++j) gv[j] = *(const f32x4*)(g + 4 * lane + 256 * j);
    const int gw = blockIdx.x * NWAVES + wave, NGW = gridDim.x * NWAVES;
    auto load_row = [&](f32x4 (&d)[4], int m) { const f32x4* xr = (const f32x4*)(X + (size_t)m * DM) + lane;
#pragma unroll
        for (int j = 0; j < 4; ++j) d[j] = xr[64 * j]; };
    auto do_row = [&](const f32x4 (&v)[4], const int m) {
        f32x4* xr = (f32x4*)(X + (size_t)m * DM) + lane; float ss = 0.f;
#pragma unroll
        for (int j = 0; j < 4; ++j) ss += (v[j].x * v[j].x + v[j].y * v[j].y) + (v[j].z * v[j].z + v[j].w * v[j].w);
        const float rs = 1.f / sqrtf(wave_sum(ss) * (1.f / DM) + RMS_EPS);
#pragma unroll
        for (int j = 0; j < 4; ++j) xr[64 * j] = v[j] * rs * gv[j]; };
    f32x4 va[4], vb[4];
    if (gw < MTOK) load_row(va, gw);
    if (gw + NGW < MTOK) load_row(vb, gw + NGW);
    for (int m = gw; m < MTOK; m += 2 * NGW) {
        { f32x4 v[4];
#pragma unroll
          for (int j = 0; j < 4; ++j) v[j] = va[j];
          if (m + 2 * NGW < MTOK) load_row(va, m + 2 * NGW);
          asm volatile("" ::: "memory");
          do_row(v, m); }
        if (m + NGW >= MTOK) break;
        { f32x4 v[4];
#pragma unroll
          for (int j = 0; j < 4; ++j) v[j] = vb[j];
          if (m + 3 * NGW < MTOK) load_row(vb, m + 3 * NGW);
          asm volatile("" ::: "memory");
          do_row(v, m + NGW); }
    }
}
__device__ __forceinline__ void phase_attention(int l, LAS unsigned char* lds) {
    int tid = threadIdx.x; asm volatile("" : "+v"(tid)); const int lane = tid & 63, wave = __builtin_amdgcn_readfirstlane(tid >> 6); (void)lane; (void)wave;
    ARGS_FRESH(A); asm volatile("" : "+s"(l));
    unsigned* qhead = (unsigned*)(A.ws + WS_CTL) + CW_QUEUE + 64 * l;
    volatile LAS unsigned* misc = (volatile LAS unsigned*)(lds + LDSCTL_OFF + 128);
    bf16* QKV = (bf16*)(A.ws + WS_QKV); const size_t BUF = (size_t)MTOK * 512;
    const float lam = ((const float*)(A.ws + WS_CTL))[CW_LAM + l];
    const float post = 1.f - (0.8f - 0.6f * expf(-0.3f * (float)l));
    unsigned nxt = 0u; if (tid == 0) nxt = atomicAdd(qhead, 1u);
    for (;;) {
        if (tid == 0) misc[0] = nxt;
        __syncthreads();
        const int idx = (int)misc[0];
        __syncthreads();
        if (idx >= att::N_ATT_UNITS) break;
        if (tid == 0) nxt = atomicAdd(qhead, 1u);
        if (idx < att::N_DIFF_UNITS) {
            const int qb = 15 - idx / 32, bh = idx % 32, b = bh >> 2, h = bh & 3;
            att::diff_unit((LAS char*)lds, b, h, qb, QKV + 0 * BUF, QKV + 3 * BUF, QKV + 4 * BUF, lam, post, A.in[5] + (size_t)l * 512 + h * 128);
        } else if (idx < att::N_DIFF_UNITS + att::N_FOX_UNITS) {
            int tid2 = threadIdx.x; asm volatile("" : "+v"(tid2));
            const int j = idx - att::N_DIFF_UNITS, qb = 15 - j / 64, bh = j % 64, b = bh >> 3, h = bh & 7; const size_t t0 = (size_t)b * SEQ;
            bf16* Qr = QKV + 1 * BUF + (t0 + qb * 256) * 512 + h * 64;
            af::fast_pass<64, 0, 0>(Qr, QKV + 5 * BUF + t0 * 512 + h * 64, QKV + 6 * BUF + t0 * 512 + h * 64, (const float*)(A.ws + WS_CL2) + (size_t)bh * SEQ, qb, (LAS char*)lds, 0.f, tid2);
            af::fox_final((LAS char*)lds, Qr, tid2);
        } else {
            const int j = idx - att::N_DIFF_UNITS - att::N_FOX_UNITS, p = j >> 10, jj = j & 1023, bhp = jj >> 5, sub = jj & 31, b = bhp >> 2, hp = bhp & 3;
            const int nblk = 32 >> (2 * p), r = sub / nblk, blk = sub % nblk;
            att::dil_unit((LAS char*)lds, p, b, hp, r, blk, QKV + 2 * BUF, QKV + 7 * BUF, QKV + 8 * BUF, (bf16*)(A.ws + WS_DILO), (float*)(A.ws + WS_LSE));
        }
    }
}

#define GRID_SYNC() do { ARGS_FRESH(Ab); XcdBarrier bar_; bar_.bar = (unsigned*)(Ab.ws + WS_CTL) + CW_BAR; bar_.x = xb_xcc_id(); bar_.st = (volatile LAS unsigned*)(lds + LDSCTL_OFF) + 8; xcd_barrier(bar_); } while (0)
#define FRESH() ARGS_FRESH(A); unsigned char* ws = A.ws; int l = lyr; asm volatile("" : "+s"(l))
__device__ __forceinline__ void layer_phases(const int lyr, LAS unsigned char* lds, const int G, const int bx) {
        phase_cumsum(lds);
        { FRESH(); pg8::Gemm g{(const bf16*)(ws + WS_XN), (const bf16*)(ws + WS_W + (size_t)l * W_LAYER + W_QKV), MTOK, 4608, 1024}; pg8::StaticOrder S; S.init(MTOK, 4608, G, bx);
          pg8::EpiQKV E{(bf16*)(ws + WS_QKV)};

          pg8::gemm_phase<pg8::EpiQKV, pg8::StaticOrder, true, true>(lds, g, S, E);
          }
        GRID_SYNC();
        phase_attention(lyr, lds);
        GRID_SYNC();
        { FRESH(); pg8::Gemm g{(const bf16*)(ws + WS_XN), (const bf16*)(ws + WS_W + (size_t)l * W_LAYER + W_ZG), MTOK, 4608, 1024}; pg8::StaticOrder S; S.init(MTOK, 4608, G, bx);
          pg8::EpiZG E{(bf16*)(ws + WS_QKV), (bf16*)(ws + WS_GATES), (const bf16*)(ws + WS_DILO), (const float*)(ws + WS_LSE)};

          pg8::gemm_phase<pg8::EpiZG, pg8::StaticOrder, true, true>(lds, g, S, E);
          }
        GRID_SYNC();
        { FRESH(); pg8::StaticOrder S; S.init(MTOK, 1024, G, bx);
          pg8::Gemm g{(const bf16*)(ws + WS_QKV), (const bf16*)(ws + WS_W + (size_t)l * W_LAYER + W_B), MTOK, 1024, 512}; pg8::EpiBranch<0> E{(const bf16*)(ws + WS_GATES), (bf16*)(ws + WS_XN)};

          pg8::gemm_phase<pg8::EpiBranch<0>, pg8::StaticOrder, false, true>(lds, g, S, E);
          }
        { FRESH(); pg8::StaticOrder S; S.init(MTOK, 1024, G, bx);
          pg8::Gemm g{(const bf16*)(ws + WS_QKV + QKV_BUF), (const bf16*)(ws + WS_W + (size_t)l * W_LAYER + W_B + (size_t)1 * 1024 * 512 * 2), MTOK, 1024, 512}; pg8::EpiBranch<1> E{(const bf16*)(ws + WS_GATES), (bf16*)(ws + WS_XN)};

          pg8::gemm_phase<pg8::EpiBranch<1>, pg8::StaticOrder, false, true>(lds, g, S, E);
          }
        { FRESH(); pg8::StaticOrder S; S.init(MTOK, 1024, G, bx);
          pg8::Gemm g{(const bf16*)(ws + WS_QKV + 2 * QKV_BUF), (const bf16*)(ws + WS_W + (size_t)l * W_LAYER + W_B + (size_t)2 * 1024 * 512 * 2), MTOK, 1024, 512}; pg8::EpiBranch<2> E{(const bf16*)(ws + WS_GATES), (bf16*)(ws + WS_XN)};

          pg8::gemm_phase<pg8::EpiBranch<2>, pg8::StaticOrder, false, true>(lds, g, S, E);
          }
        GRID_SYNC();
        { FRESH(); pg8::Gemm g{(const bf16*)(ws + WS_XN), (const bf16*)(ws + WS_W + (size_t)l * W_LAYER + W_O), MTOK, 1024, 1024}; pg8::StaticOrder S; S.init(MTOK, 1024, G, bx);
          pg8::EpiOut E{l == 0 ? A.in[0] : A.out, A.out};

          pg8::gemm_phase<pg8::EpiOut, pg8::StaticOrder, false, true>(lds, g, S, E);
          }
        GRID_SYNC();
        if (lyr + 1 < NLAYER) { phase_norm(lyr + 1, false, lds); GRID_SYNC(); }
    }

__global__ void __launch_bounds__(NWAVES * 64, 2) fwd_megakernel(Args Akarg) {
    extern __shared__ __attribute__((aligned(16))) unsigned char lds_raw[];
    LAS unsigned char* lds = (LAS unsigned char*)lds_raw;
    const int G = gridDim.x, bx = blockIdx.x;
    if (threadIdx.x < 64) ((LAS unsigned*)(lds + LDSCTL_OFF))[threadIdx.x] = 0u;
    __syncthreads();
    { ARGS_FRESH(A); (void)xcd_barrier_post((unsigned*)(A.ws + WS_CTL) + CW_BAR, (volatile LAS unsigned*)(lds + LDSCTL_OFF) + 8); }
    phase_weights(lds);
    __syncthreads();
    phase_norm(0, true, lds);
    GRID_SYNC();
    layer_phases(0, lds, G, bx);
    layer_phases(1, lds, G, bx);
    phase_final();
}

extern "C" void kernel_launch(void* const* d_in, const int* in_sizes, int n_in, void* d_out, int out_size, void* d_ws, size_t ws_size, hipStream_t stream) {
    static int grid = 0;
    if (grid == 0) {
        if (n_in != 9 || in_sizes[0] != MTOK * DM || out_size != MTOK * DM || ws_size < WS_END) { fprintf(stderr, "kernel_launch: unexpected shapes (n_in %d, in0 %d, out %d, ws %zu); nothing launched\n", n_in, n_in > 0 ? in_sizes[0] : -1, out_size, ws_size); grid = -1; return; }
        int dev = 0, cus = 0, per_cu = 0;
        if (hipGetDevice(&dev) != hipSuccess || hipDeviceGetAttribute(&cus, hipDeviceAttributeMultiprocessorCount, dev) != hipSuccess) { grid = -1; return; }
        if (hipFuncSetAttribute((const void*)fwd_megakernel, hipFuncAttributeMaxDynamicSharedMemorySize, LDS_BYTES) != hipSuccess) { fprintf(stderr, "kernel_launch: hipFuncSetAttribute failed\n"); grid = -1; return; }
        if (hipOccupancyMaxActiveBlocksPerMultiprocessor(&per_cu, (const void*)fwd_megakernel, NWAVES * 64, LDS_BYTES) != hipSuccess || per_cu < 1) { fprintf(stderr, "kernel_launch: occupancy query says %d blocks per CU\n", per_cu); (void)hipGetLastError(); grid = -1; return; }
        grid = cus * per_cu;
    }
    if (grid < 0) return;
    if (hipMemsetAsync((char*)d_ws + WS_CTL, 0, CTL_ZERO_BYTES, stream) != hipSuccess) { fprintf(stderr, "kernel_launch: hipMemsetAsync failed\n"); return; }
    Args a{};
    for (int i = 0; i < 9; ++i) a.in[i] = (const float*)d_in[i];
    a.out = (float*)d_out; a.ws = (unsigned char*)d_ws;
    void* args[] = {&a};
    hipError_t e = hipLaunchCooperativeKernel((const void*)fwd_megakernel, dim3(grid), dim3(NWAVES * 64), args, LDS_BYTES, stream);
    if (e != hipSuccess) fprintf(stderr, "kernel_launch: cooperative launch failed: %s (grid %d)\n", hipGetErrorString(e), grid);
}
```

Before: 3.153 ms.

## Fuse branch GEMMs, pair dilated attention blocks, retile gate layout, stagger exp2

Merges the three per-branch projection GEMMs into one scheduled phase with a z index that offsets the A and B pointers, so the waits between separate gemm phases go away. Gates are stored in a tile-contiguous layout and read with nontemporal loads. Dilated attention now processes two query blocks per unit, sharing K/V staging across a 4-slot pipeline, which halves the unit count. The exp2 work in diff attention is interleaved with the PV MFMAs, and the work queue seeds its first unit from blockIdx instead of an atomic. The cost is added complexity and a risk of correctness problems from the gate layout change and the branch accumulation order.

```diff
diff --git a/kernel.hip b/kernel.hip
--- a/kernel.hip
+++ b/kernel.hip
@@ -33,7 +33,7 @@
 __host__ __device__ __forceinline__ void stage_rc(int b, int& R, int& C) { const int st = b / 1024, sb = b % 1024, swz = sb ^ (((sb >> 9) & 1) << 5); R = (st >> 1) * 16 + swz / 64; C = (st & 1) * 32 + (swz % 64) / 2; }
 __host__ __device__ __forceinline__ int perm32(int rho) { const int n = rho >> 4, i = rho & 15; return 8 * (i >> 2) + 4 * n + (i & 3); }
 
-struct Unit { int pm, pn; };
+struct Unit { int pm, pn, z; };
 struct Gemm { const bf16_t* A; const bf16_t* Bt; int M, N, K; };
 
 struct StaticOrder {
@@ -43,8 +43,16 @@
         const long L = (long)i * G + c; if (L >= nwg) return false;
         int wgid = (int)L; { const int q = nwg / NXCD, r = nwg % NXCD, xcd = wgid % NXCD, off = wgid / NXCD; wgid = (xcd < r ? xcd * (q + 1) : r * (q + 1) + (xcd - r) * q) + off; }
         const int nig = WGM * nN, gid = wgid / nig, fm = gid * WGM, gsz = (nM - fm) < WGM ? (nM - fm) : WGM;
-        u.pm = fm + ((wgid % nig) % gsz); u.pn = (wgid % nig) / gsz; return true;
-    }
+        u.pm = fm + ((wgid % nig) % gsz); u.pn = (wgid % nig) / gsz; u.z = 0; return true;
+    }
+    __device__ __forceinline__ void a_ready(const Unit&) const {}
+    __device__ __forceinline__ void done(const Unit&) const {}
+};
+
+struct BranchOrder {
+    StaticOrder S; int cnt;
+    __host__ __device__ void init(int M, int N, int G_, int c_) { S.init(M, N, G_, c_); Unit t; cnt = 0; while (S.next(cnt, t)) ++cnt; }
+    __host__ __device__ bool next(int i, Unit& u) const { if (cnt == 0 || i >= 3 * cnt) return false; const int z = i / cnt; S.next(i - z * cnt, u); u.z = z; return true; }
     __device__ __forceinline__ void a_ready(const Unit&) const {}
     __device__ __forceinline__ void done(const Unit&) const {}
 };
@@ -91,7 +99,7 @@
 #pragma unroll
                 for (int m = 0; m < 4; ++m)
 #pragma unroll
-                    for (int bj = 0; bj < 2; ++bj) ov[m][bj] = *(const u32x4*)(yb + off0 + (unsigned)((ai * HALF + m * 16) * 512 + bj * HALF));
+                    for (int bj = 0; bj < 2; ++bj) ov[m][bj] = __builtin_nontemporal_load((const u32x4*)(yb + off0 + (unsigned)((ai * HALF + m * 16) * 512 + bj * HALF)));
                 asm volatile("" ::: "memory");
 #pragma unroll
                 for (int m = 0; m < 4; ++m) {
@@ -144,51 +152,52 @@
                         *(u32x4*)(yb + off) = pack8(y); }
                     asm volatile("" ::: "memory"); }
         } else {
-            const unsigned off0 = (unsigned)row0 * 3072u + (unsigned)((u.pn - 6) * 256 + wc * 32 + 8 * fq);
+            const unsigned off0 = ((unsigned)(u.pm * 12 + (u.pn - 6)) * 8192u + (unsigned)((wr * 4 + wc) * 1024 + fq * 16 + fr)) * 8u;
 #pragma unroll
             for (int ai = 0; ai < 2; ++ai)
 #pragma unroll
                 for (int m = 0; m < 4; ++m) {
 #pragma unroll
-                    for (int bj = 0; bj < 2; ++bj) { const unsigned off = off0 + (unsigned)((ai * HALF + m * 16) * 3072 + bj * HALF);
+                    for (int bj = 0; bj < 2; ++bj) { const unsigned off = off0 + (unsigned)(((ai * 4 + m) * 2 + bj) * 512);
                         f32x4 e0 = acc[ai][bj][m][0] * (-LOG2E), e1 = acc[ai][bj][m][1] * (-LOG2E); asm volatile("" : "+v"(e0), "+v"(e1));
 #pragma unroll
                         for (int i = 0; i < 4; ++i) { e0[i] = __builtin_amdgcn_exp2f(e0[i]); e1[i] = __builtin_amdgcn_exp2f(e1[i]); }
                         e0 = e0 + 1.f; e1 = e1 + 1.f; asm volatile("" : "+v"(e0), "+v"(e1));
                         float g[8] = {__builtin_amdgcn_rcpf(e0[0]), __builtin_amdgcn_rcpf(e0[1]), __builtin_amdgcn_rcpf(e0[2]), __builtin_amdgcn_rcpf(e0[3]), __builtin_amdgcn_rcpf(e1[0]), __builtin_amdgcn_rcpf(e1[1]), __builtin_amdgcn_rcpf(e1[2]), __builtin_amdgcn_rcpf(e1[3])};
-                        *(u32x4*)(gates + off) = pack8(g); }
+                        __builtin_nontemporal_store(pack8(g), (u32x4*)(gates + off)); }
                     asm volatile("" ::: "memory"); }
         }
     }
 };
 
-template <int NBR> struct EpiBranch {
+struct EpiBranchZ {
     static constexpr bool PERM = true, AFTER_DRAIN = false;
     const bf16_t* gates; bf16_t* merged;
     __device__ __forceinline__ void operator()(const f32x4 (&acc)[2][2][4][2], const Unit& u, int wr, int wc, int fr, int fq) const {
-        const int row0 = u.pm * BM + wr * 64 + fr; const int col0 = u.pn * BM + wc * 32 + 8 * fq;
+        const bool rmw = u.z > 0;
+        const bf16_t* gt = gates + ((size_t)(u.pm * 12 + u.z * 4 + u.pn) * 8192 + (size_t)((wr * 4 + wc) * 1024 + fq * 16 + fr)) * 8;
+        bf16_t* mp0 = merged + (size_t)(u.pm * BM + wr * 64 + fr) * 1024 + (u.pn * BM + wc * 32 + 8 * fq);
 #pragma unroll
         for (int ai = 0; ai < 2; ++ai) {
             u32x4 gv[4][2], mv[4][2];
 #pragma unroll
             for (int m = 0; m < 4; ++m)
 #pragma unroll
-                for (int bj = 0; bj < 2; ++bj) { const int row = row0 + ai * HALF + m * 16, col = col0 + bj * HALF;
-                    gv[m][bj] = *(const u32x4*)(gates + (size_t)row * 3072 + NBR * 1024 + col);
-                    if (NBR > 0) mv[m][bj] = *(const u32x4*)(merged + (size_t)row * 1024 + col); }
+                for (int bj = 0; bj < 2; ++bj) {
+                    gv[m][bj] = __builtin_nontemporal_load((const u32x4*)(gt + ((ai * 4 + m) * 2 + bj) * 512));
+                    if (rmw) mv[m][bj] = *(const u32x4*)(mp0 + (ai * HALF + m * 16) * 1024 + bj * HALF); }
             asm volatile("" ::: "memory");
 #pragma unroll
-            for (int m = 0; m < 4; ++m) { const int row = row0 + ai * HALF + m * 16;
-#pragma unroll
-                for (int bj = 0; bj < 2; ++bj) { const int col = col0 + bj * HALF;
+            for (int m = 0; m < 4; ++m) {
+#pragma unroll
+                for (int bj = 0; bj < 2; ++bj) {
                     float g[8]; unpack8(gv[m][bj], g);
-                    f32x4 v0 = acc[ai][bj][m][0], v1 = acc[ai][bj][m][1]; asm volatile("" : "+v"(v0), "+v"(v1));
+                    const f32x4 v0 = acc[ai][bj][m][0], v1 = acc[ai][bj][m][1];
                     float r[8] = {g[0] * v0[0], g[1] * v0[1], g[2] * v0[2], g[3] * v0[3], g[4] * v1[0], g[5] * v1[1], g[6] * v1[2], g[7] * v1[3]};
-                    bf16_t* mp = merged + (size_t)row * 1024 + col;
-                    if (NBR > 0) { float old[8]; unpack8(mv[m][bj], old);
+                    if (rmw) { float old[8]; unpack8(mv[m][bj], old);
 #pragma unroll
                         for (int i = 0; i < 8; ++i) r[i] += old[i]; }
-                    *(u32x4*)mp = pack8(r); }
+                    *(u32x4*)(mp0 + (ai * HALF + m * 16) * 1024 + bj * HALF) = pack8(r); }
                 asm volatile("" ::: "memory"); } }
     }
 };
@@ -219,7 +228,7 @@
 };
 
 
-template <class Epi, class Sched, bool ALIGN_EPI = false, bool SP2 = false>
+template <class Epi, class Sched, bool ALIGN_EPI = false, bool SP2 = false, size_t ZA = 0, size_t ZB = 0>
 __device__ __forceinline__ void gemm_phase(PG8_LAS unsigned char* lds, const Gemm g, const Sched& S, const Epi& E) {
     int tid_l = threadIdx.x; asm volatile("" : "+v"(tid_l));
     const int tid = tid_l, wid = __builtin_amdgcn_readfirstlane(tid >> 6), lane = tid & 63, wr = wid >> 2, wc = wid & 3, fr = lane & 15, fq = lane >> 4;
@@ -257,7 +266,7 @@
 #pragma unroll
                 for (int n = 0; n < 2; ++n) acc[a][b][m][n] = (f32x4){0.f, 0.f, 0.f, 0.f};
     bf16x8 At[4][2], B0[2][2], B1[2][2];
-    const char* cA = (const char*)g.A + (size_t)cur.pm * tstep; const char* cB = (const char*)g.Bt + (size_t)cur.pn * tstep;
+    const char* cA = (const char*)g.A + (size_t)cur.pm * tstep + (size_t)cur.z * ZA; const char* cB = (const char*)g.Bt + (size_t)cur.pn * tstep + (size_t)cur.z * ZB;
     S.a_ready(cur);
     if constexpr (SP2) {
         PG8_STAGE(PG8_SB(0, 0), cB, voffB); PG8_STAGE(PG8_SB(0, 1), cB + hstep, voffB); PG8_STAGE(PG8_SA(0, 0), cA, voffA); PG8_STAGE(PG8_SA(0, 1), cA + hstep, voffA);
@@ -274,7 +283,7 @@
     }
     for (;;) {
         const bool has_next = S.next(ui + 1, nxt);
-        const char* nA = has_next ? (const char*)g.A + (size_t)nxt.pm * tstep : cA; const char* nB = has_next ? (const char*)g.Bt + (size_t)nxt.pn * tstep : cB;
+        const char* nA = has_next ? (const char*)g.A + (size_t)nxt.pm * tstep + (size_t)nxt.z * ZA : cA; const char* nB = has_next ? (const char*)g.Bt + (size_t)nxt.pn * tstep + (size_t)nxt.z * ZB : cB;
         for (int t = 0; t < nt; t += 2) {
             const bool last = (t == nt - 2);
             const char* a1 = cA + (size_t)(t + 1) * kstep;
@@ -352,7 +361,6 @@
 typedef unsigned u32x2 __attribute__((ext_vector_type(2)));
 constexpr int L_K = 0, L_V = 16384, L_B = 49152, L_MISC = 49152 + 512;
 constexpr float ATT_THR = 64.f;
-constexpr int L2_K = 0, L2_V = 32768;
 constexpr int L_OA = 65536;
 constexpr int ATT_LDS_BYTES = L_OA + 65536;
 
@@ -459,9 +467,7 @@
             const float mb = mnew - base, mb1 = mb - c32;
             { float nmb = -mb, nmb1 = -mb1; asm volatile("" : "+v"(nmb), "+v"(nmb1)); p0 = p0 + nmb; p1 = p1 + nmb1; }
 #pragma unroll
-            for (int g = 0; g < 16; ++g) { p0[g] = __builtin_amdgcn_exp2f(p0[g]); p1[g] = __builtin_amdgcn_exp2f(p1[g]); }
-            const float ps = hsum16(p0 + p1);
-            l = l * alpha + ps;
+            for (int g = 0; g < 8; ++g) p0[g] = __builtin_amdgcn_exp2f(p0[g]);
             if (__any(mnew > m)) {
 #pragma unroll
                 for (int i = 0; i < DV / 32; ++i)
@@ -471,7 +477,7 @@
             m = mnew;
             u32x4 pw[4];
 #pragma unroll
-            for (int j = 0; j < 4; ++j) { pw[0][j] = cvtpk(p0[2 * j], p0[2 * j + 1]); pw[1][j] = cvtpk(p0[8 + 2 * j], p0[9 + 2 * j]); pw[2][j] = cvtpk(p1[2 * j], p1[2 * j + 1]); pw[3][j] = cvtpk(p1[8 + 2 * j], p1[9 + 2 * j]); }
+            for (int j = 0; j < 4; ++j) pw[0][j] = cvtpk(p0[2 * j], p0[2 * j + 1]);
             __builtin_amdgcn_sched_barrier(0);
             const LAS char* vb = lds + L_V + buf * 16384 + vlane;
             s16x4 lo_[2][DV / 32], hh_[2][DV / 32];
@@ -486,6 +492,24 @@
 #pragma unroll
                 for (int i = 0; i < DV / 32; ++i) { const s16x4 lo = lo_[ks & 1][i], hh = hh_[ks & 1][i]; const bf16x8 vf = (bf16x8){lo[0], lo[1], lo[2], lo[3], hh[0], hh[1], hh[2], hh[3]};
                     o[i] = MFMA32(vf, __builtin_bit_cast(bf16x8, pw[ks]), o[i]); }
+                if (ks == 0) {
+#pragma unroll
+                    for (int g = 8; g < 16; ++g) p0[g] = __builtin_amdgcn_exp2f(p0[g]);
+#pragma unroll
+                    for (int j = 0; j < 4; ++j) pw[1][j] = cvtpk(p0[8 + 2 * j], p0[9 + 2 * j]);
+                } else if (ks == 1) {
+#pragma unroll
+                    for (int g = 0; g < 8; ++g) p1[g] = __builtin_amdgcn_exp2f(p1[g]);
+#pragma unroll
+                    for (int j = 0; j < 4; ++j) pw[2][j] = cvtpk(p1[2 * j], p1[2 * j + 1]);
+                } else if (ks == 2) {
+#pragma unroll
+                    for (int g = 8; g < 16; ++g) p1[g] = __builtin_amdgcn_exp2f(p1[g]);
+#pragma unroll
+                    for (int j = 0; j < 4; ++j) pw[3][j] = cvtpk(p1[8 + 2 * j], p1[9 + 2 * j]);
+                    const float ps = hsum16(p0 + p1);
+                    l = l * alpha + ps;
+                }
                 __builtin_amdgcn_sched_barrier(0);
             }
         }
@@ -546,130 +570,181 @@
             *(u32x2*)(orow + dv0) = wv; }
 }
 
-__device__ __forceinline__ void fox_unit(LAS char* lds, int b, int h, int qb, bf16_t* FQ, const bf16_t* FK, const bf16_t* FV, const float* cl2) {
+constexpr int LP_K = 0, LP_V = 65536;
+struct DilSub { bf16x8 qf[4]; f32x16 o[2]; float m, l; int q0; };
+__device__ __forceinline__ void dil_tile(LAS char* lds, const float slope2, const f32x16& kc, const int t, DilSub& S, const int wq, const int hs, const int r32, const int hi, const int vlane, const bool msk0, const bool msk1) {
+    const int slot = t & 3, qw0 = S.q0 + 32 * wq, myq = qw0 + r32;
+    const LAS char* kb = lds + LP_K + slot * 16384 + hs * 8192 + hi * 1024 + r32 * 16;
+    f32x16 p0, p1;
+#pragma unroll
+    for (int d0 = 0; d0 < 4; ++d0) {
+        const bf16x8 k0 = *(const LAS bf16x8*)(kb + d0 * 2048), k1 = *(const LAS bf16x8*)(kb + d0 * 2048 + 512);
+        if (d0 == 0) { p0 = MFMA32(k0, S.qf[0], kc); p1 = MFMA32(k1, S.qf[0], kc); }
+        else { p0 = MFMA32(k0, S.qf[d0], p0); p1 = MFMA32(k1, S.qf[d0], p1); }
+    }
+    __builtin_amdgcn_sched_barrier(0);
+    const float base = slope2 * (float)(64 * t - myq), c32 = 32.f * slope2;
+    {
+        const int dq = myq - 64 * t - 4 * hi;
+        if (msk0) {
+#pragma unroll
+            for (int g = 0; g < 16; ++g) { const int cg = (g & 3) + 8 * (g >> 2); p0[g] = ((unsigned)(dq - cg) <= 128u) ? p0[g] : -INFINITY; }
+        }
+        if (msk1) {
+#pragma unroll
+            for (int g = 0; g < 16; ++g) { const int cg = (g & 3) + 8 * (g >> 2); p1[g] = ((unsigned)(dq - cg - 32) <= 128u) ? p1[g] : -INFINITY; }
+        }
+    }
+    float mx0 = p0[0], mx1 = p1[0];
+#pragma unroll
+    for (int g = 1; g < 16; ++g) { mx0 = fmaxf(mx0, p0[g]); mx1 = fmaxf(mx1, p1[g]); }
+    const float mx = half_max(fmaxf(mx0, mx1 + c32));
+    const float mt_ = mx + base; const float mnew = (mt_ > S.m + ATT_THR) ? mt_ : S.m;
+    const float alpha = __builtin_amdgcn_exp2f(S.m - mnew);
+    const float mb = mnew - base, mb1 = mb - c32;
+    { float nmb = -mb, nmb1 = -mb1; asm volatile("" : "+v"(nmb), "+v"(nmb1)); p0 = p0 + nmb; p1 = p1 + nmb1; }
+#pragma unroll
+    for (int g = 0; g < 16; ++g) p0[g] = __builtin_amdgcn_exp2f(p0[g]);
+    if (__any(mnew > S.m)) {
+#pragma unroll
+        for (int i = 0; i < 2; ++i)
+#pragma unroll
+            for (int g = 0; g < 16; ++g) S.o[i][g] *= alpha;
+    }
+    S.m = mnew;
+    u32x4 pw[4];
+#pragma unroll
+    for (int j = 0; j < 4; ++j) { pw[0][j] = cvtpk(p0[2 * j], p0[2 * j + 1]); pw[1][j] = cvtpk(p0[8 + 2 * j], p0[9 + 2 * j]); }
+    __builtin_amdgcn_sched_barrier(0);
+    const LAS char* vb = lds + LP_V + slot * 16384 + hs * 8192 + vlane;
+#pragma unroll
+    for (int ks = 0; ks < 4; ++ks) {
+#pragma unroll
+        for (int i = 0; i < 2; ++i) {
+            const s16x4 lo = vtr(vb + i * 4096 + ks * 1024), hh = vtr(vb + i * 4096 + ks * 1024 + 512);
+            const bf16x8 vf = (bf16x8){lo[0], lo[1], lo[2], lo[3], hh[0], hh[1], hh[2], hh[3]};
+            S.o[i] = MFMA32(vf, __builtin_bit_cast(bf16x8, pw[ks]), S.o[i]);
+        }
+        if (ks == 0) {
+#pragma unroll
+            for (int g = 0; g < 16; ++g) p1[g] = __builtin_amdgcn_exp2f(p1[g]);
+#pragma unroll
+            for (int j = 0; j < 4; ++j) { pw[2][j] = cvtpk(p1[2 * j], p1[2 * j + 1]); pw[3][j] = cvtpk(p1[8 + 2 * j], p1[9 + 2 * j]); }
+            const float ps = hsum16(p0 + p1);
+            S.l = S.l * alpha + ps;
+        }
+        if (ks == 1) __builtin_amdgcn_sched_barrier(0);
+    }
+}
+__device__ __forceinline__ void dil_half(LAS char* lds, const float slope2, const f32x16& kc, const int t, const int hb, DilSub& S, const int wq, const int hs, const int r32, const int hi, const int vlane, const bool msk) {
+    const int slot = t & 3, qw0 = S.q0 + 32 * wq, myq = qw0 + r32;
+    const LAS char* kb = lds + LP_K + slot * 16384 + hs * 8192 + hi * 1024 + r32 * 16 + hb * 512;
+    f32x16 p;
+#pragma unroll
+    for (int d0 = 0; d0 < 4; ++d0) { const bf16x8 k = *(const LAS bf16x8*)(kb + d0 * 2048); p = MFMA32(k, S.qf[d0], d0 == 0 ? kc : p); }
+    __builtin_amdgcn_sched_barrier(0);
+    const float base = slope2 * (float)(64 * t + 32 * hb - myq);
+    if (msk) {
+        const int dq = myq - 64 * t - 32 * hb - 4 * hi;
+#pragma unroll
+        for (int g = 0; g < 16; ++g) { const int cg = (g & 3) + 8 * (g >> 2); p[g] = ((unsigned)(dq - cg) <= 128u) ? p[g] : -INFINITY; }
+    }
+    float mx0 = p[0];
+#pragma unroll
+    for (int g = 1; g < 16; ++g) mx0 = fmaxf(mx0, p[g]);
+    const float mx = half_max(mx0);
+    const float mt_ = mx + base; const float mnew = (mt_ > S.m + ATT_THR) ? mt_ : S.m;
+    const float alpha = __builtin_amdgcn_exp2f(S.m - mnew);
+    { float nmb = base - mnew; asm volatile("" : "+v"(nmb)); p = p + nmb; }
+#pragma unroll
+    for (int g = 0; g < 16; ++g) p[g] = __builtin_amdgcn_exp2f(p[g]);
+    if (__any(mnew > S.m)) {
+#pragma unroll
+        for (int i = 0; i < 2; ++i)
+#pragma unroll
+            for (int g = 0; g < 16; ++g) S.o[i][g] *= alpha;
+    }
+    S.m = mnew;
+    u32x4 pw[2];
+#pragma unroll
+    for (int j = 0; j < 4; ++j) { pw[0][j] = cvtpk(p[2 * j], p[2 * j + 1]); pw[1][j] = cvtpk(p[8 + 2 * j], p[9 + 2 * j]); }
+    float ps = 0.f;
+#pragma unroll
+    for (int g = 0; g < 16; ++g) ps += p[g];
+    S.l = S.l * alpha + ps;
+    __builtin_amdgcn_sched_barrier(0);
+    const LAS char* vb = lds + LP_V + slot * 16384 + hs * 8192 + vlane + hb * 2048;
+#pragma unroll
+    for (int ks = 0; ks < 2; ++ks)
+#pragma unroll
+        for (int i = 0; i < 2; ++i) {
+            const s16x4 lo = vtr(vb + i * 4096 + ks * 1024), hh = vtr(vb + i * 4096 + ks * 1024 + 512);
+            const bf16x8 vf = (bf16x8){lo[0], lo[1], lo[2], lo[3], hh[0], hh[1], hh[2], hh[3]};
+            S.o[i] = MFMA32(vf, __builtin_bit_cast(bf16x8, pw[ks]), S.o[i]);
+        }
+}
+__device__ __forceinline__ void dil_step(LAS char* lds, const float slope2, const f32x16& kc, const int t, DilSub& S, const int wq, const int hs, const int r32, const int hi, const int vlane) {
+    const int qw0 = S.q0 + 32 * wq, k0 = 64 * t, k1 = 64 * t + 32;
+    const bool inv0 = (k0 > qw0 + 31) || (k0 + 31 < qw0 - 128), inv1 = (k1 > qw0 + 31) || (k1 + 31 < qw0 - 128);
+    const bool msk0 = !((k0 + 31 <= qw0) && (k0 >= qw0 - 97)), msk1 = !((k1 + 31 <= qw0) && (k1 >= qw0 - 97));
+    if (inv0 && inv1) return;
+    if (inv1) dil_half(lds, slope2, kc, t, 0, S, wq, hs, r32, hi, vlane, msk0);
+    else if (inv0) dil_half(lds, slope2, kc, t, 1, S, wq, hs, r32, hi, vlane, msk1);
+    else dil_tile(lds, slope2, kc, t, S, wq, hs, r32, hi, vlane, msk0, msk1);
+}
+__device__ __forceinline__ void dil_pair(LAS char* lds, int p, int b, int hp, int r, int j, const bf16_t* CQ, const bf16_t* CK, const bf16_t* CV, bf16_t* dilo, float* lse) {
     int tid = threadIdx.x; asm volatile("" : "+v"(tid));
     const int lane = tid & 63, r32 = lane & 31, hi = lane >> 5;
     const int w = __builtin_amdgcn_readfirstlane(tid >> 6);
-    const int q0 = qb * 256, myq = q0 + 32 * w + r32;
+    const int wq = (w & 1) | ((w >> 2) << 1), hs = (w >> 1) & 1;
+    const int d = 1 << (2 * p), h = 2 * hp + hs;
     const size_t tok0 = (size_t)b * SEQ;
-    PassArgs a; a.kpitch = 512; a.kbias = cl2; a.qbias = cl2[myq]; a.slope2 = 0.f; a.q0 = q0;
-    a.q = FQ + (tok0 + myq) * 512 + h * 64; a.k = FK + tok0 * 512 + h * 64; a.v = FV + tok0 * 512 + h * 64;
-    f32x16 o[2]; float m, l;
-    attn_pass<64, 1>(lds, a, o, m, l, tid);
-    store_o64(FQ + (tok0 + myq) * 512 + h * 64, o, 1.f / half_sum(l), hi);
-}
-
-__device__ __forceinline__ void dil_pass2h(LAS char* lds, const PassArgs& a, f32x16 (&o)[2], float& m_out, float& l_out, const int tid) {
-    const int lane = tid & 63, r32 = lane & 31, hi = lane >> 5;
-    const int w = __builtin_amdgcn_readfirstlane(tid >> 6);
-    const int wq = (w & 1) | ((w >> 2) << 1), hs = (w >> 1) & 1;
-    const int qw0 = a.q0 + 32 * wq, myq = qw0 + r32;
-    const int t_begin = a.q0 >= 128 ? ((a.q0 - 128) >> 6) : 0;
-    const int t_end = (a.q0 + 128) >> 6;
-    const int tw_hi = (qw0 + 31) >> 6;
-    const int tw_lo = qw0 > 128 ? ((qw0 - 128) >> 6) : 0;
-    bf16x8 qf[4];
-#pragma unroll
-    for (int d0 = 0; d0 < 4; ++d0) qf[d0] = *(const bf16x8*)(a.q + d0 * 16 + hi * 8);
+    const long kpitch = 512L * d;
+    const float slope2 = __builtin_amdgcn_exp2f(-(float)(h + 1)) * LOG2E * (float)d;
+    const bf16_t* kbase = CK + (tok0 + r) * 512 + hp * 128; const bf16_t* vbase = CV + (tok0 + r) * 512 + hp * 128;
+    DilSub SA, SB; SA.q0 = 256 * j; SB.q0 = 256 * j + 128;
+    const size_t tokA = tok0 + (size_t)(SA.q0 + 32 * wq + r32) * d + r, tokB = tok0 + (size_t)(SB.q0 + 32 * wq + r32) * d + r;
+#pragma unroll
+    for (int d0 = 0; d0 < 4; ++d0) { SA.qf[d0] = *(const bf16x8*)(CQ + tokA * 512 + h * 64 + d0 * 16 + hi * 8); SB.qf[d0] = *(const bf16x8*)(CQ + tokB * 512 + h * 64 + d0 * 16 + hi * 8); }
 #pragma unroll
     for (int i = 0; i < 2; ++i)
 #pragma unroll
-        for (int g = 0; g < 16; ++g) o[i][g] = 0.f;
-    float m = -1e30f, l = 0.f;
+        for (int g = 0; g < 16; ++g) { SA.o[i][g] = 0.f; SB.o[i][g] = 0.f; }
+    SA.m = SB.m = -1e30f; SA.l = SB.l = 0.f;
     f32x16 kc;
 #pragma unroll
-    for (int g = 0; g < 16; ++g) kc[g] = a.slope2 * (float)((g & 3) + 8 * (g >> 2) + 4 * hi);
-    const bf16_t* ksrc = a.k + (long)lane * a.kpitch + 8 * w;
-    const bf16_t* vsrc = a.v + (long)(16 * (w & 3) + (lane >> 2)) * a.kpitch + 32 * (w >> 2) + 8 * (lane & 3);
-    const long tstride = 64 * a.kpitch;
-#define D2_ISSUE(t, buf) do { \
-        __builtin_amdgcn_global_load_lds((const unsigned*)(ksrc + (long)(t) * tstride), (LAS unsigned*)(lds + L2_K + (buf) * 16384 + w * 1024), 16, 0, 0); \
-        __builtin_amdgcn_global_load_lds((const unsigned*)(ksrc + (long)(t) * tstride + 64), (LAS unsigned*)(lds + L2_K + (buf) * 16384 + 8192 + w * 1024), 16, 0, 0); \
-        __builtin_amdgcn_global_load_lds((const unsigned*)(vsrc + (long)(t) * tstride), (LAS unsigned*)(lds + L2_V + (buf) * 16384 + w * 1024), 16, 0, 0); \
-        __builtin_amdgcn_global_load_lds((const unsigned*)(vsrc + (long)(t) * tstride + 64), (LAS unsigned*)(lds + L2_V + (buf) * 16384 + (w + 8) * 1024), 16, 0, 0); \
+    for (int g = 0; g < 16; ++g) kc[g] = slope2 * (float)((g & 3) + 8 * (g >> 2) + 4 * hi);
+    const bf16_t* ksrc = kbase + (long)lane * kpitch + 8 * w;
+    const bf16_t* vsrc = vbase + (long)(16 * (w & 3) + (lane >> 2)) * kpitch + 32 * (w >> 2) + 8 * (lane & 3);
+    const long tstride = 64 * kpitch;
+#define DP_ISSUE(t) do { const int sl_ = (t) & 3; \
+        __builtin_amdgcn_global_load_lds((const unsigned*)(ksrc + (long)(t) * tstride), (LAS unsigned*)(lds + LP_K + sl_ * 16384 + w * 1024), 16, 0, 0); \
+        __builtin_amdgcn_global_load_lds((const unsigned*)(ksrc + (long)(t) * tstride + 64), (LAS unsigned*)(lds + LP_K + sl_ * 16384 + 8192 + w * 1024), 16, 0, 0); \
+        __builtin_amdgcn_global_load_lds((const unsigned*)(vsrc + (long)(t) * tstride), (LAS unsigned*)(lds + LP_V + sl_ * 16384 + w * 1024), 16, 0, 0); \
+        __builtin_amdgcn_global_load_lds((const unsigned*)(vsrc + (long)(t) * tstride + 64), (LAS unsigned*)(lds + LP_V + sl_ * 16384 + (w + 8) * 1024), 16, 0, 0); \
     } while (0)
-    D2_ISSUE(t_begin, 0);
+    const int tA_b = j > 0 ? 4 * j - 2 : 0, tA_e = 4 * j + 2, tB_b = 4 * j, tB_e = 4 * j + 4;
+    DP_ISSUE(tA_b); DP_ISSUE(tA_b + 1);
     __syncthreads();
     const int vlane = ((lane >> 4) & 1) * 32 + (lane & 3) * 8 + (4 * hi + ((lane & 15) >> 2)) * 64;
-    for (int t = t_begin; t < t_end; ++t) {
-        const int buf = (t - t_begin) & 1;
-        if (t + 1 < t_end) D2_ISSUE(t + 1, buf ^ 1);
-        if (t >= tw_lo && t <= tw_hi) {
-            const LAS char* kb = lds + L2_K + buf * 16384 + hs * 8192 + hi * 1024 + r32 * 16;
-            f32x16 p0, p1;
-#pragma unroll
-            for (int d0 = 0; d0 < 4; ++d0) {
-                const bf16x8 k0 = *(const LAS bf16x8*)(kb + d0 * 2048), k1 = *(const LAS bf16x8*)(kb + d0 * 2048 + 512);
-                if (d0 == 0) { p0 = MFMA32(k0, qf[0], kc); p1 = MFMA32(k1, qf[0], kc); }
-                else { p0 = MFMA32(k0, qf[d0], p0); p1 = MFMA32(k1, qf[d0], p1); }
-            }
-            __builtin_amdgcn_sched_barrier(0);
-            const float base = a.slope2 * (float)(64 * t - myq), c32 = 32.f * a.slope2;
-            const bool bnd = (64 * t + 63 > qw0) || (64 * t < qw0 + 31 - 128);
-            if (bnd) {
-                const int dq = myq - 64 * t - 4 * hi;
-#pragma unroll
-                for (int g = 0; g < 16; ++g) {
-                    const int cg = (g & 3) + 8 * (g >> 2);
-                    const bool v0 = (unsigned)(dq - cg) <= 128u, v1 = (unsigned)(dq - cg - 32) <= 128u;
-                    p0[g] = v0 ? p0[g] : -INFINITY; p1[g] = v1 ? p1[g] : -INFINITY;
-                }
-            }
-            float mx0 = p0[0], mx1 = p1[0];
-#pragma unroll
-            for (int g = 1; g < 16; ++g) { mx0 = fmaxf(mx0, p0[g]); mx1 = fmaxf(mx1, p1[g]); }
-            const float mx = half_max(fmaxf(mx0, mx1 + c32));
-            const float mt_ = mx + base; const float mnew = (mt_ > m + ATT_THR) ? mt_ : m;
-            const float alpha = __builtin_amdgcn_exp2f(m - mnew);
-            const float mb = mnew - base, mb1 = mb - c32;
-            { float nmb = -mb, nmb1 = -mb1; asm volatile("" : "+v"(nmb), "+v"(nmb1)); p0 = p0 + nmb; p1 = p1 + nmb1; }
-#pragma unroll
-            for (int g = 0; g < 16; ++g) { p0[g] = __builtin_amdgcn_exp2f(p0[g]); p1[g] = __builtin_amdgcn_exp2f(p1[g]); }
-            const float ps = hsum16(p0 + p1);
-            l = l * alpha + ps;
-            if (__any(mnew > m)) {
-#pragma unroll
-                for (int i = 0; i < 2; ++i)
-#pragma unroll
-                    for (int g = 0; g < 16; ++g) o[i][g] *= alpha;
-            }
-            m = mnew;
-            u32x4 pw[4];
-#pragma unroll
-            for (int j = 0; j < 4; ++j) { pw[0][j] = cvtpk(p0[2 * j], p0[2 * j + 1]); pw[1][j] = cvtpk(p0[8 + 2 * j], p0[9 + 2 * j]); pw[2][j] = cvtpk(p1[2 * j], p1[2 * j + 1]); pw[3][j] = cvtpk(p1[8 + 2 * j], p1[9 + 2 * j]); }
-            __builtin_amdgcn_sched_barrier(0);
-            const LAS char* vb = lds + L2_V + buf * 16384 + hs * 8192 + vlane;
-#pragma unroll
-            for (int ks = 0; ks < 4; ++ks)
-#pragma unroll
-                for (int i = 0; i < 2; ++i) {
-                    const s16x4 lo = vtr(vb + i * 4096 + ks * 1024), hh = vtr(vb + i * 4096 + ks * 1024 + 512);
-                    const bf16x8 vf = (bf16x8){lo[0], lo[1], lo[2], lo[3], hh[0], hh[1], hh[2], hh[3]};
-                    o[i] = MFMA32(vf, __builtin_bit_cast(bf16x8, pw[ks]), o[i]);
-                }
-        }
-        __syncthreads();
-    }
-#undef D2_ISSUE
-    m_out = m; l_out = l;
-}
-__device__ __forceinline__ void dil_unit(LAS char* lds, int p, int b, int hp, int r, int blk, const bf16_t* CQ, const bf16_t* CK, const bf16_t* CV, bf16_t* dilo, float* lse) {
-    int tid = threadIdx.x; asm volatile("" : "+v"(tid));
-    const int lane = tid & 63, r32 = lane & 31, hi = lane >> 5;
-    const int w = __builtin_amdgcn_readfirstlane(tid >> 6);
-    const int d = 1 << (2 * p), h = 2 * hp + ((w >> 1) & 1);
-    const int q0 = blk * 128, myq = q0 + 32 * ((w & 1) | ((w >> 2) << 1)) + r32;
-    const size_t tok0 = (size_t)b * SEQ, tok = tok0 + (size_t)myq * d + r;
-    PassArgs a; a.kpitch = 512L * d; a.kbias = nullptr; a.qbias = 0.f; a.q0 = q0;
-    a.slope2 = __builtin_amdgcn_exp2f(-(float)(h + 1)) * LOG2E * (float)d;
-    a.q = CQ + tok * 512 + h * 64; a.k = CK + (tok0 + r) * 512 + hp * 128; a.v = CV + (tok0 + r) * 512 + hp * 128;
-    f32x16 o[2]; float m, l;
-    dil_pass2h(lds, a, o, m, l, tid);
-    const float lt = half_sum(l);
-    store_o64(dilo + ((size_t)p * MTOK + tok) * 512 + h * 64, o, 1.f / lt, hi);
-    if (hi == 0) lse[((size_t)p * MTOK + tok) * 8 + h] = m + log2f(lt);
-}
-constexpr int N_DIFF_UNITS = 512, N_FOX_UNITS = 1024, N_DIL_UNITS = 3072, N_ATT_UNITS = N_DIFF_UNITS + N_FOX_UNITS + N_DIL_UNITS;
+    { const int qw0 = SA.q0 + 32 * wq; const int tw_hi = (qw0 + 31) >> 6, tw_lo = qw0 > 128 ? ((qw0 - 128) >> 6) : 0;
+      for (int t = tA_b; t < tA_e; ++t) {
+          if (t + 2 < tB_e) DP_ISSUE(t + 2);
+          if (t >= tw_lo && t <= tw_hi) dil_step(lds, slope2, kc, t, SA, wq, hs, r32, hi, vlane);
+          __syncthreads();
+      } }
+    { const float lt = half_sum(SA.l);
+      store_o64(dilo + ((size_t)p * MTOK + tokA) * 512 + h * 64, SA.o, 1.f / lt, hi);
+      if (hi == 0) lse[((size_t)p * MTOK + tokA) * 8 + h] = SA.m + log2f(lt); }
+    { const int qw0 = SB.q0 + 32 * wq; const int tw_hi = (qw0 + 31) >> 6, tw_lo = qw0 > 128 ? ((qw0 - 128) >> 6) : 0;
+      for (int t = tB_b; t < tB_e; ++t)
+          if (t >= tw_lo && t <= tw_hi) dil_step(lds, slope2, kc, t, SB, wq, hs, r32, hi, vlane); }
+    { const float lt = half_sum(SB.l);
+      store_o64(dilo + ((size_t)p * MTOK + tokB) * 512 + h * 64, SB.o, 1.f / lt, hi);
+      if (hi == 0) lse[((size_t)p * MTOK + tokB) * 8 + h] = SB.m + log2f(lt); }
+#undef DP_ISSUE
+}
+constexpr int N_DIFF_UNITS = 512, N_FOX_UNITS = 1024, N_DIL_UNITS = 1536, N_ATT_UNITS = N_DIFF_UNITS + N_FOX_UNITS + N_DIL_UNITS;
 #undef LAS
 }
 
@@ -939,7 +1014,7 @@
     const int k0 = 64 * kb;
     float t[32];
 #pragma unroll
-    for (int i = 0; i < 32; ++i) { const int kk = 2 * i + (lane >> 5); t[i] = W[(size_t)(k0 + kk) * ldw + (lane & 31)]; }
+    for (int i = 0; i < 32; ++i) { const int kk = 2 * i + (lane >> 5); t[i] = __builtin_nontemporal_load(W + (size_t)(k0 + kk) * ldw + (lane & 31)); }
     asm volatile("" ::: "memory");
 #pragma unroll
     for (int i = 0; i < 32; ++i) { const int kk = 2 * i + (lane >> 5); scr[kk * 33 + (lane & 31)] = t[i]; }
@@ -1079,7 +1154,7 @@
     const int gw = blockIdx.x * NWAVES + wave, NGW = gridDim.x * NWAVES;
     auto load_row = [&](f32x4 (&d)[4], int m) { const f32x4* xr = (const f32x4*)(xin + (size_t)m * DM) + lane;
 #pragma unroll
-        for (int j = 0; j < 4; ++j) d[j] = xr[64 * j]; };
+        for (int j = 0; j < 4; ++j) d[j] = first ? __builtin_nontemporal_load(xr + 64 * j) : xr[64 * j]; };
     auto do_row = [&](f32x4 (&v)[4], const int m) {
         float ss = 0.f;
 #pragma unroll
@@ -1194,14 +1269,14 @@
     bf16* QKV = (bf16*)(A.ws + WS_QKV); const size_t BUF = (size_t)MTOK * 512;
     const float lam = ((const float*)(A.ws + WS_CTL))[CW_LAM + l];
     const float post = 1.f - (0.8f - 0.6f * expf(-0.3f * (float)l));
-    unsigned nxt = 0u; if (tid == 0) nxt = atomicAdd(qhead, 1u);
+    unsigned nxt = blockIdx.x;
     for (;;) {
         if (tid == 0) misc[0] = nxt;
         __syncthreads();
         const int idx = (int)misc[0];
         __syncthreads();
         if (idx >= att::N_ATT_UNITS) break;
-        if (tid == 0) nxt = atomicAdd(qhead, 1u);
+        if (tid == 0) nxt = atomicAdd(qhead, 1u) + gridDim.x;
         if (idx < att::N_DIFF_UNITS) {
             const int qb = 15 - idx / 32, bh = idx % 32, b = bh >> 2, h = bh & 3;
             att::diff_unit((LAS char*)lds, b, h, qb, QKV + 0 * BUF, QKV + 3 * BUF, QKV + 4 * BUF, lam, post, A.in[5] + (size_t)l * 512 + h * 128);
@@ -1212,9 +1287,9 @@
             af::fast_pass<64, 0, 0>(Qr, QKV + 5 * BUF + t0 * 512 + h * 64, QKV + 6 * BUF + t0 * 512 + h * 64, (const float*)(A.ws + WS_CL2) + (size_t)bh * SEQ, qb, (LAS char*)lds, 0.f, tid2);
             af::fox_final((LAS char*)lds, Qr, tid2);
         } else {
-            const int j = idx - att::N_DIFF_UNITS - att::N_FOX_UNITS, p = j >> 10, jj = j & 1023, bhp = jj >> 5, sub = jj & 31, b = bhp >> 2, hp = bhp & 3;
-            const int nblk = 32 >> (2 * p), r = sub / nblk, blk = sub % nblk;
-            att::dil_unit((LAS char*)lds, p, b, hp, r, blk, QKV + 2 * BUF, QKV + 7 * BUF, QKV + 8 * BUF, (bf16*)(A.ws + WS_DILO), (float*)(A.ws + WS_LSE));
+            const int j = idx - att::N_DIFF_UNITS - att::N_FOX_UNITS, p = j >> 9, jj = j & 511, bhp = jj >> 4, sub = jj & 15, b = bhp >> 2, hp = bhp & 3;
+            const int npair = 16 >> (2 * p), r = sub / npair, pj = sub % npair;
+            att::dil_pair((LAS char*)lds, p, b, hp, r, pj, QKV + 2 * BUF, QKV + 7 * BUF, QKV + 8 * BUF, (bf16*)(A.ws + WS_DILO), (float*)(A.ws + WS_LSE));
         }
     }
 }
@@ -1237,20 +1312,9 @@
           pg8::gemm_phase<pg8::EpiZG, pg8::StaticOrder, true, true>(lds, g, S, E);
           }
         GRID_SYNC();
-        { FRESH(); pg8::StaticOrder S; S.init(MTOK, 1024, G, bx);
-          pg8::Gemm g{(const bf16*)(ws + WS_QKV), (const bf16*)(ws + WS_W + (size_t)l * W_LAYER + W_B), MTOK, 1024, 512}; pg8::EpiBranch<0> E{(const bf16*)(ws + WS_GATES), (bf16*)(ws + WS_XN)};
-
-          pg8::gemm_phase<pg8::EpiBranch<0>, pg8::StaticOrder, false, true>(lds, g, S, E);
-          }
-        { FRESH(); pg8::StaticOrder S; S.init(MTOK, 1024, G, bx);
-          pg8::Gemm g{(const bf16*)(ws + WS_QKV + QKV_BUF), (const bf16*)(ws + WS_W + (size_t)l * W_LAYER + W_B + (size_t)1 * 1024 * 512 * 2), MTOK, 1024, 512}; pg8::EpiBranch<1> E{(const bf16*)(ws + WS_GATES), (bf16*)(ws + WS_XN)};
-
-          pg8::gemm_phase<pg8::EpiBranch<1>, pg8::StaticOrder, false, true>(lds, g, S, E);
-          }
-        { FRESH(); pg8::StaticOrder S; S.init(MTOK, 1024, G, bx);
-          pg8::Gemm g{(const bf16*)(ws + WS_QKV + 2 * QKV_BUF), (const bf16*)(ws + WS_W + (size_t)l * W_LAYER + W_B + (size_t)2 * 1024 * 512 * 2), MTOK, 1024, 512}; pg8::EpiBranch<2> E{(const bf16*)(ws + WS_GATES), (bf16*)(ws + WS_XN)};
-
-          pg8::gemm_phase<pg8::EpiBranch<2>, pg8::StaticOrder, false, true>(lds, g, S, E);
+        { FRESH(); pg8::BranchOrder S; S.init(MTOK, 1024, G, bx);
+          pg8::Gemm g{(const bf16*)(ws + WS_QKV), (const bf16*)(ws + WS_W + (size_t)l * W_LAYER + W_B), MTOK, 1024, 512}; pg8::EpiBranchZ E{(const bf16*)(ws + WS_GATES), (bf16*)(ws + WS_XN)};
+          pg8::gemm_phase<pg8::EpiBranchZ, pg8::BranchOrder, false, true, QKV_BUF, (size_t)1024 * 512 * 2>(lds, g, S, E);
           }
         GRID_SYNC();
         { FRESH(); pg8::Gemm g{(const bf16*)(ws + WS_XN), (const bf16*)(ws + WS_W + (size_t)l * W_LAYER + W_O), MTOK, 1024, 1024}; pg8::StaticOrder S; S.init(MTOK, 1024, G, bx);
```

Measured after the change: 2.977 ms. 1.06x faster.
